# Kernel tuning notes

Measured on AMD Instinct MI355X. Metric: run time of the kernel, lower is better.

Reference implementation:

```python
"""Hybrid decoder trunk: DEPTH layers of a macaron hybrid block whose token-mixing width is split
into two parallel head groups (Hymba style): a native-sparse-attention group (compressed /
selected / sliding-window branches with ALiBi) and an HGRN2 gated-linear-recurrence group.

Input : x (BATCH, SEQ, D_MODEL) float32 plus per-layer parameters (stacked on a leading DEPTH axis).
Output: (BATCH, SEQ, D_MODEL) float32, after a final RMSNorm.
"""
import jax, jax.numpy as jnp
from jax import lax
import numpy as np

D_MODEL = 1024
BATCH = 4
SEQ = 4096
DEPTH = 2

D_MIX = D_MODEL
EPS = 1e-6
NEG = -1e30
FORCE = 1e6
F_FLOOR = 1e-30
NSA_HEADS = 8
NSA_KV_GROUPS = 2
NSA_HD = 64
CMP_LEN = 32
CMP_STRIDE = 16
CMP_HID = 256
SEL_BLOCK = 64
SEL_TOPK = 16
SEL_QBLOCK = 32
WINDOW = 512
WIN_QBLOCK = 128
HG_HEADS = 4
HG_DK = 128
HG_DV = 128
HG_CHUNK = 64
D_FF = 2752

NSA_WIDTH = NSA_HEADS * NSA_HD
HG_WIDTH = HG_HEADS * HG_DV
KV_W = NSA_KV_GROUPS * NSA_HD
IN_SIZES = (NSA_WIDTH, KV_W, KV_W, KV_W, KV_W, KV_W, KV_W, NSA_HEADS * 3,
            HG_HEADS * HG_DK, HG_HEADS * HG_DK, HG_WIDTH, HG_WIDTH)
IN_COLS = sum(IN_SIZES)
IN_SPLITS = tuple(int(v) for v in np.cumsum(IN_SIZES)[:-1])


def rms_norm(x, g):
    xf = x.astype(jnp.float32)
    y = xf * lax.rsqrt(jnp.mean(xf * xf, axis=-1, keepdims=True) + EPS)
    return (y * g.astype(jnp.float32)).astype(x.dtype)


def swiglu(x, w_gu, w_down):
    gate, up = jnp.split(x @ w_gu, 2, axis=-1)
    return (jax.nn.silu(gate) * up) @ w_down


def alibi_slopes(n):
    return jnp.asarray([2.0 ** (-8.0 * (i + 1) / n) for i in range(n)], dtype=jnp.float32)


def compress(kv, pos_emb, w1, w2):
    B, S, G, dk = kv.shape
    chunks = kv.reshape(B, S // CMP_STRIDE, CMP_STRIDE, G, dk)
    blocks = jnp.concatenate([chunks[:, :-1], chunks[:, 1:]], axis=2) + pos_emb[:, None, :]
    nb = blocks.shape[1]
    flat = blocks.transpose(0, 1, 3, 2, 4).reshape(B, nb, G, CMP_LEN * dk)
    return jax.nn.gelu(flat @ w1) @ w2


def nsa_group(q, k_c, v_c, k_s, v_s, k_w, v_w, gate_logits,
              cmp_pos_k, cmp_pos_v, cmp_k_w1, cmp_k_w2, cmp_v_w1, cmp_v_w2):
    B, S = q.shape[:2]
    G, Hg, dk = NSA_KV_GROUPS, NSA_HEADS // NSA_KV_GROUPS, NSA_HD
    scale = dk ** -0.5
    slopes = alibi_slopes(NSA_HEADS).reshape(G, Hg)
    q5 = q.reshape(B, S, G, Hg, dk)
    kv4 = lambda t: t.reshape(B, S, G, dk)
    pos = jnp.arange(S, dtype=jnp.int32)

    kc = compress(kv4(k_c), cmp_pos_k, cmp_k_w1, cmp_k_w2)
    vc = compress(kv4(v_c), cmp_pos_v, cmp_v_w1, cmp_v_w2)
    nb = kc.shape[1]
    blk_end = jnp.arange(nb, dtype=jnp.int32) * CMP_STRIDE + (CMP_LEN - 1)
    dist_c = pos[:, None] - blk_end[None, :]
    s_c = jnp.einsum('bsgnd,bcgd->bsgnc', q5, kc).astype(jnp.float32) * scale
    s_c = s_c - slopes[:, :, None] * dist_c.astype(jnp.float32)[:, None, None, :]
    s_c = jnp.where((dist_c >= 0)[:, None, None, :], s_c, NEG)
    p_c = jax.nn.softmax(s_c, axis=-1)
    p_c = jnp.where((pos >= CMP_LEN - 1)[:, None, None, None], p_c, 0.0)
    o_cmp = jnp.einsum('bsgnc,bcgd->bsgnd', p_c.astype(vc.dtype), vc)

    imp = p_c.sum(axis=3)
    padded = jnp.pad(imp, ((0, 0), (0, 0), (0, 0), (1, 1)))
    chunk_imp = padded[..., :-1] + padded[..., 1:]
    ns = S // SEL_BLOCK
    p_slc = chunk_imp.reshape(B, S, G, ns, SEL_BLOCK // CMP_STRIDE).sum(-1)
    blk = jnp.arange(ns, dtype=jnp.int32)
    cur = pos // SEL_BLOCK
    forced = (blk[None] == 0) | (blk[None] == cur[:, None]) | (blk[None] == cur[:, None] - 1)
    causal = blk[None] * SEL_BLOCK <= pos[:, None]
    score = jnp.where(forced[:, None], FORCE, jnp.where(causal[:, None], p_slc, NEG))
    n_sel = min(SEL_TOPK, ns)
    _, sel_idx = lax.top_k(score, n_sel)

    k_blocks = kv4(k_s).reshape(B, ns, SEL_BLOCK, G, dk).transpose(0, 3, 1, 2, 4)
    v_blocks = kv4(v_s).reshape(B, ns, SEL_BLOCK, G, dk).transpose(0, 3, 1, 2, 4)
    nq = S // SEL_QBLOCK
    b_ix = jnp.arange(B)[:, None, None, None]
    g_ix = jnp.arange(G)[None, None, :, None]
    l_ar = jnp.arange(SEL_BLOCK, dtype=jnp.int32)

    def sel_step(args):
        qb, idx, qi = args
        kg = k_blocks[b_ix, g_ix, idx]
        vg = v_blocks[b_ix, g_ix, idx]
        s = jnp.einsum('btgnd,btgkld->btgnkl', qb, kg).astype(jnp.float32) * scale
        qpos = qi * SEL_QBLOCK + jnp.arange(SEL_QBLOCK, dtype=jnp.int32)
        kpos = idx[..., None] * SEL_BLOCK + l_ar
        dist = qpos[None, :, None, None, None] - kpos
        s = s - slopes[None, None, :, :, None, None] * dist.astype(jnp.float32)[:, :, :, None]
        s = jnp.where((dist >= 0)[:, :, :, None], s, NEG)
        p = jax.nn.softmax(s.reshape(s.shape[:4] + (-1,)), axis=-1).reshape(s.shape)
        return jnp.einsum('btgnkl,btgkld->btgnd', p.astype(vg.dtype), vg)

    o_sel = lax.map(sel_step, (q5.reshape(B, nq, SEL_QBLOCK, G, Hg, dk).swapaxes(0, 1),
                               sel_idx.reshape(B, nq, SEL_QBLOCK, G, n_sel).swapaxes(0, 1),
                               jnp.arange(nq, dtype=jnp.int32)))
    o_sel = o_sel.swapaxes(0, 1).reshape(B, S, G, Hg, dk)

    nwq = S // WIN_QBLOCK
    n_kb = WINDOW // WIN_QBLOCK + 1
    kw_len = n_kb * WIN_QBLOCK

    def band(t):
        tp = jnp.pad(kv4(t), ((0, 0), (WINDOW, 0), (0, 0), (0, 0)))
        tp = tp.reshape(B, nwq + WINDOW // WIN_QBLOCK, WIN_QBLOCK, G, dk)
        return jnp.concatenate([tp[:, j:j + nwq] for j in range(n_kb)], axis=2).swapaxes(0, 1)

    def win_step(args):
        qb, kb, vb, qi = args
        s = jnp.einsum('btgnd,bkgd->btgnk', qb, kb).astype(jnp.float32) * scale
        qpos = qi * WIN_QBLOCK + jnp.arange(WIN_QBLOCK, dtype=jnp.int32)
        kpos = qi * WIN_QBLOCK - WINDOW + jnp.arange(kw_len, dtype=jnp.int32)
        dist = qpos[:, None] - kpos[None, :]
        valid = (dist >= 0) & (dist < WINDOW) & (kpos >= 0)[None, :]
        s = s - slopes[None, None, :, :, None] * dist.astype(jnp.float32)[None, :, None, None, :]
        s = jnp.where(valid[None, :, None, None, :], s, NEG)
        p = jax.nn.softmax(s, axis=-1)
        return jnp.einsum('btgnk,bkgd->btgnd', p.astype(vb.dtype), vb)

    o_win = lax.map(win_step, (q5.reshape(B, nwq, WIN_QBLOCK, G, Hg, dk).swapaxes(0, 1),
                               band(k_w), band(v_w), jnp.arange(nwq, dtype=jnp.int32)))
    o_win = o_win.swapaxes(0, 1).reshape(B, S, G, Hg, dk)

    g = jax.nn.sigmoid(gate_logits.astype(jnp.float32)).reshape(B, S, G, Hg, 3)
    o = (g[..., 0:1] * o_cmp.astype(jnp.float32) + g[..., 1:2] * o_sel.astype(jnp.float32)
         + g[..., 2:3] * o_win.astype(jnp.float32))
    return o.reshape(B, S, NSA_WIDTH).astype(q.dtype)


def hgrn2_group(q, f_logit, i_in, g_in, lower_bound, out_norm):
    B, S = q.shape[:2]
    H, dk, dv, C = HG_HEADS, HG_DK, HG_DV, HG_CHUNK
    qf = jax.nn.silu(q.astype(jnp.float32)).reshape(B, S, H, dk)
    lb = lower_bound.astype(jnp.float32)
    z = f_logit.astype(jnp.float32)
    f = lb + (1.0 - lb) * jax.nn.sigmoid(z)
    logf = jnp.log(jnp.maximum(f, F_FLOOR)).reshape(B, S, H, dk)
    kf = ((1.0 - lb) * jax.nn.sigmoid(-z)).reshape(B, S, H, dk)
    vf = i_in.astype(jnp.float32).reshape(B, S, H, dv)
    nc = S // C
    to_chunks = lambda t: t.reshape(B, nc, C, H, t.shape[-1]).transpose(1, 0, 3, 2, 4)
    tril = jnp.tril(jnp.ones((C, C), dtype=bool))

    def step(state, inp):
        qc, kc, vc, lf = inp
        b = jnp.cumsum(lf, axis=2)
        decay = b[:, :, :, None, :] - b[:, :, None, :, :]
        decay = jnp.exp(jnp.where(tril[:, :, None], decay, NEG))
        a = jnp.einsum('bhtd,bhtsd,bhsd->bhts', qc, decay, kc)
        o_intra = jnp.einsum('bhts,bhsv->bhtv', a, vc)
        o_inter = jnp.einsum('bhtd,bhdv->bhtv', qc * jnp.exp(b), state)
        b_last = b[:, :, -1]
        new_state = (jnp.exp(b_last)[..., None] * state
                     + jnp.einsum('bhsd,bhsv->bhdv', kc * jnp.exp(b_last[:, :, None] - b), vc))
        return new_state, o_intra + o_inter

    state0 = jnp.zeros((B, H, dk, dv), jnp.float32)
    _, o = lax.scan(step, state0, (to_chunks(qf), to_chunks(kf), to_chunks(vf), to_chunks(logf)))
    o = o.transpose(1, 0, 3, 2, 4).reshape(B, S, H, dv)
    o = o * lax.rsqrt(jnp.mean(o * o, axis=-1, keepdims=True) + EPS) * out_norm.astype(jnp.float32)
    o = o.reshape(B, S, HG_WIDTH) * jax.nn.silu(g_in.astype(jnp.float32))
    return o.astype(q.dtype)


def hybrid_mixer(h, w_in, cmp_pos_k, cmp_pos_v, cmp_k_w1, cmp_k_w2, cmp_v_w1, cmp_v_w2,
                 lower_bound, hg_norm, w_out):
    parts = jnp.split(h @ w_in, IN_SPLITS, axis=-1)
    nq, k_c, v_c, k_s, v_s, k_w, v_w, gl, hq, hf, hi, hg = parts
    o_nsa = nsa_group(nq, k_c, v_c, k_s, v_s, k_w, v_w, gl,
                      cmp_pos_k, cmp_pos_v, cmp_k_w1, cmp_k_w2, cmp_v_w1, cmp_v_w2)
    o_hg = hgrn2_group(hq, hf, hi, hg, lower_bound, hg_norm)
    return jnp.concatenate([o_nsa, o_hg], axis=-1) @ w_out


def setup_inputs(seed: int = 0) -> dict:
    key = jax.random.key(seed)
    ks = jax.random.split(key, 20)
    nrm = lambda k, shape, s: jax.random.normal(k, shape, jnp.float32) * s
    gain = lambda k, shape: 1.0 + 0.02 * jax.random.normal(k, shape, jnp.float32)
    L = DEPTH
    return {
        "x": jax.random.normal(ks[0], (BATCH, SEQ, D_MODEL), jnp.float32),
        "ffn1_norm": gain(ks[1], (L, D_MODEL)),
        "ffn1_w_gu": nrm(ks[2], (L, D_MODEL, 2 * D_FF), D_MODEL ** -0.5),
        "ffn1_w_down": nrm(ks[3], (L, D_FF, D_MODEL), D_FF ** -0.5),
        "mix_norm": gain(ks[4], (L, D_MODEL)),
        "w_in": nrm(ks[5], (L, D_MODEL, IN_COLS), D_MODEL ** -0.5),
        "cmp_pos_k": nrm(ks[6], (L, CMP_LEN, NSA_HD), 0.02),
        "cmp_pos_v": nrm(ks[7], (L, CMP_LEN, NSA_HD), 0.02),
        "cmp_k_w1": nrm(ks[8], (L, CMP_LEN * NSA_HD, CMP_HID), (CMP_LEN * NSA_HD) ** -0.5),
        "cmp_k_w2": nrm(ks[9], (L, CMP_HID, NSA_HD), CMP_HID ** -0.5),
        "cmp_v_w1": nrm(ks[10], (L, CMP_LEN * NSA_HD, CMP_HID), (CMP_LEN * NSA_HD) ** -0.5),
        "cmp_v_w2": nrm(ks[11], (L, CMP_HID, NSA_HD), CMP_HID ** -0.5),
        "hgrn_lower_bound": nrm(ks[12], (L, HG_HEADS * HG_DK), 0.1),
        "hgrn_out_norm": gain(ks[13], (L, HG_DV)),
        "w_out": nrm(ks[14], (L, D_MIX, D_MODEL), D_MIX ** -0.5),
        "ffn2_norm": gain(ks[15], (L, D_MODEL)),
        "ffn2_w_gu": nrm(ks[16], (L, D_MODEL, 2 * D_FF), D_MODEL ** -0.5),
        "ffn2_w_down": nrm(ks[17], (L, D_FF, D_MODEL), D_FF ** -0.5),
        "final_norm": gain(ks[18], (D_MODEL,)),
    }


def reference(x, ffn1_norm, ffn1_w_gu, ffn1_w_down, mix_norm, w_in, cmp_pos_k, cmp_pos_v,
              cmp_k_w1, cmp_k_w2, cmp_v_w1, cmp_v_w2, hgrn_lower_bound, hgrn_out_norm, w_out,
              ffn2_norm, ffn2_w_gu, ffn2_w_down, final_norm):
    lb_sm = jax.nn.softmax(hgrn_lower_bound.astype(jnp.float32), axis=0)
    lower_bounds = jnp.cumsum(lb_sm, axis=0) - lb_sm[0]
    h = x
    for l in range(DEPTH):
        h = h + 0.5 * swiglu(rms_norm(h, ffn1_norm[l]), ffn1_w_gu[l], ffn1_w_down[l])
        h = h + hybrid_mixer(rms_norm(h, mix_norm[l]), w_in[l], cmp_pos_k[l], cmp_pos_v[l],
                             cmp_k_w1[l], cmp_k_w2[l], cmp_v_w1[l], cmp_v_w2[l],
                             lower_bounds[l], hgrn_out_norm[l], w_out[l])
        h = h + 0.5 * swiglu(rms_norm(h, ffn2_norm[l]), ffn2_w_gu[l], ffn2_w_down[l])
    return rms_norm(h, final_norm)
```

## Files before the change

kernel.hip:

```cpp
#include <hip/hip_runtime.h>
#include <hip/hip_cooperative_groups.h>
#include <cstdio>
#include <cstdint>
namespace cg = cooperative_groups;
namespace pg8 {
#define PG8_LAS __attribute__((address_space(3)))
typedef unsigned short bf16_t;
typedef short bf16x8 __attribute__((ext_vector_type(8)));
typedef float f32x4 __attribute__((ext_vector_type(4)));
typedef unsigned u32x4 __attribute__((ext_vector_type(4)));
constexpr int BM = 256, BK = 64, HALF = 128, HTB = HALF * BK * 2  , STAGE_BYTES = 8 * HTB, NXCD = 8, WGM = 8;

__host__ __device__ __forceinline__ int lds_byte(int r, int c) { const int st = (r >> 4) * 2 + (c >> 5), rr = r & 15, cc = c & 31, ob = rr * 64 + cc * 2; return st * 1024 + (ob ^ (((ob >> 9) & 1) << 5)); }
__host__ __device__ __forceinline__ void stage_rc(int b, int& R, int& C) { const int st = b / 1024, sb = b % 1024, swz = sb ^ (((sb >> 9) & 1) << 5); R = (st >> 1) * 16 + swz / 64; C = (st & 1) * 32 + (swz % 64) / 2; }
__host__ __device__ __forceinline__ int perm32(int rho) { const int n = rho >> 4, i = rho & 15; return 8 * (i >> 2) + 4 * n + (i & 3); }

struct Unit { int pm, pn; };
struct Gemm { const bf16_t* A; const bf16_t* Bt; int M, N, K; };

struct StaticOrder {
    int nM, nN, nwg, G, c;
    __host__ __device__ void init(int M, int N, int G_, int c_) { nM = M / BM; nN = N / BM; nwg = nM * nN; G = G_; c = c_; }
    __host__ __device__ bool next(int i, Unit& u) const {
        const long L = (long)i * G + c; if (L >= nwg) return false;
        int wgid = (int)L; { const int q = nwg / NXCD, r = nwg % NXCD, xcd = wgid % NXCD, off = wgid / NXCD; wgid = (xcd < r ? xcd * (q + 1) : r * (q + 1) + (xcd - r) * q) + off; }
        const int nig = WGM * nN, gid = wgid / nig, fm = gid * WGM, gsz = (nM - fm) < WGM ? (nM - fm) : WGM;
        u.pm = fm + ((wgid % nig) % gsz); u.pn = (wgid % nig) / gsz; return true;
    }
    __device__ __forceinline__ void a_ready(const Unit&) const {}
    __device__ __forceinline__ void done(const Unit&) const {}
};

__device__ __forceinline__ unsigned cvt_pk_bf16(float lo, float hi) { unsigned r; asm volatile("v_cvt_pk_bf16_f32 %0, %1, %2" : "=v"(r) : "v"(lo), "v"(hi)); return r; }
template <class Epi, class Sched, bool ALIGN_EPI = false, bool SP2 = false>
__device__ __forceinline__ void gemm_phase(PG8_LAS unsigned char* lds, const Gemm g, const Sched& S, const Epi& E) {
    int tid_l = threadIdx.x; asm volatile("" : "+v"(tid_l)); const int tid = tid_l, wid = __builtin_amdgcn_readfirstlane(tid >> 6), lane = tid & 63, wr = wid >> 2, wc = wid & 3, fr = lane & 15, fq = lane >> 4;
    const int K = g.K, nt = K / BK;
    unsigned voffA[2], voffB[2];
#pragma unroll
    for (int i = 0; i < 2; ++i) { int R, C; stage_rc(tid * 16 + i * 8192, R, C); const int Rb = Epi::PERM ? ((R & ~31) + perm32(R & 31)) : R;
        voffA[i] = (unsigned)(R * K + C) * 2u; voffB[i] = (unsigned)(Rb * K + C) * 2u; }
    const size_t kstep = (size_t)(BK * 2);
    const size_t hstep = (size_t)HALF * K * 2;
    const size_t tstep = 2 * hstep;
    const unsigned ldsw = (unsigned)wid * 1024u;
    const int aoff = lds_byte(wr * 64 + fr, fq * 8), boff = lds_byte(wc * 32 + fr, fq * 8);
#define PG8_SA(b, h) (((b) * 2 + (h)) * HTB)
#define PG8_SB(b, h) ((4 + (b) * 2 + (h)) * HTB)
#define PG8_STAGE(bufoff, gbase, voff) do { _Pragma("unroll") for (int _i = 0; _i < 2; ++_i) \
        __builtin_amdgcn_global_load_lds((const unsigned*)((const char*)(gbase) + (voff)[_i]), (PG8_LAS unsigned*)(lds + (bufoff) + ldsw + _i * 8192), 16, 0, 0); } while (0)
#define PG8_LDA(dst, b, h) do { _Pragma("unroll") for (int m = 0; m < 4; ++m) _Pragma("unroll") for (int k = 0; k < 2; ++k) dst[m][k] = *(const PG8_LAS bf16x8*)(lds + PG8_SA(b, h) + aoff + m * 2048 + k * 1024); } while (0)
#define PG8_LDB(dst, b, h) do { _Pragma("unroll") for (int n = 0; n < 2; ++n) _Pragma("unroll") for (int k = 0; k < 2; ++k) dst[n][k] = *(const PG8_LAS bf16x8*)(lds + PG8_SB(b, h) + boff + n * 2048 + k * 1024); } while (0)
#define PG8_MMA(ai, bj, At, Bt) do { __builtin_amdgcn_s_setprio(1); _Pragma("unroll") for (int m = 0; m < 4; ++m) _Pragma("unroll") for (int n = 0; n < 2; ++n) _Pragma("unroll") for (int k = 0; k < 2; ++k) \
        acc[ai][bj][m][n] = __builtin_amdgcn_mfma_f32_16x16x32_bf16(Bt[n][k], At[m][k], acc[ai][bj][m][n], 0, 0, 0); __builtin_amdgcn_s_setprio(0); } while (0)
#define PG8_WAIT_V(n) asm volatile("s_waitcnt vmcnt(" #n ")" ::: "memory")
#define PG8_WAIT_L(n) asm volatile("s_waitcnt lgkmcnt(" #n ")" ::: "memory")
#define PG8_BAR __builtin_amdgcn_s_barrier()
#define PG8_SCHED __builtin_amdgcn_sched_barrier(0)
    Unit cur, nxt; int ui = 0;
    if (!S.next(0, cur)) return;
    f32x4 acc[2][2][4][2];
#pragma unroll
    for (int a = 0; a < 2; ++a)
#pragma unroll
        for (int b = 0; b < 2; ++b)
#pragma unroll
            for (int m = 0; m < 4; ++m)
#pragma unroll
                for (int n = 0; n < 2; ++n) acc[a][b][m][n] = (f32x4){0.f, 0.f, 0.f, 0.f};
    bf16x8 At[4][2], B0[2][2], B1[2][2];
    const char* cA = (const char*)g.A + (size_t)cur.pm * tstep; const char* cB = (const char*)g.Bt + (size_t)cur.pn * tstep;
    S.a_ready(cur);
    if constexpr (SP2) {
        PG8_STAGE(PG8_SB(0, 0), cB, voffB); PG8_STAGE(PG8_SB(0, 1), cB + hstep, voffB); PG8_STAGE(PG8_SA(0, 0), cA, voffA); PG8_STAGE(PG8_SA(0, 1), cA + hstep, voffA);
        if (wr == 1) PG8_BAR;
        PG8_WAIT_V(2); PG8_BAR;
        PG8_STAGE(PG8_SB(1, 0), cB + kstep, voffB); PG8_STAGE(PG8_SA(1, 0), cA + kstep, voffA); PG8_STAGE(PG8_SB(1, 1), cB + hstep + kstep, voffB);
        PG8_WAIT_V(6); PG8_BAR;
    } else {
        PG8_STAGE(PG8_SB(0, 0), cB, voffB); PG8_STAGE(PG8_SA(0, 0), cA, voffA); PG8_STAGE(PG8_SB(0, 1), cB + hstep, voffB); PG8_STAGE(PG8_SA(0, 1), cA + hstep, voffA);
        if (wr == 1) PG8_BAR;
        PG8_WAIT_V(4); PG8_BAR;
        PG8_STAGE(PG8_SB(1, 0), cB + kstep, voffB); PG8_STAGE(PG8_SA(1, 0), cA + kstep, voffA); PG8_STAGE(PG8_SB(1, 1), cB + hstep + kstep, voffB);
        PG8_WAIT_V(6); PG8_BAR;
    }
    for (;;) {
        const bool has_next = S.next(ui + 1, nxt);
        const char* nA = has_next ? (const char*)g.A + (size_t)nxt.pm * tstep : cA; const char* nB = has_next ? (const char*)g.Bt + (size_t)nxt.pn * tstep : cB;
        for (int t = 0; t < nt; t += 2) {
            const bool last = (t == nt - 2);
            const char* a1 = cA + (size_t)(t + 1) * kstep;
            const char* a2 = last ? nA : cA + (size_t)(t + 2) * kstep; const char* b2 = last ? nB : cB + (size_t)(t + 2) * kstep;
            const char* a3 = a2 + kstep; const char* b3 = b2 + kstep;
            if (last && has_next) S.a_ready(nxt);
            if constexpr (SP2) {
            PG8_LDB(B0, 0, 0); PG8_LDB(B1, 0, 1); PG8_SCHED; PG8_LDA(At, 0, 0); PG8_STAGE(PG8_SA(1, 1), a1 + hstep, voffA);
            PG8_WAIT_V(8); PG8_WAIT_L(0); PG8_BAR; PG8_MMA(0, 0, At, B0); PG8_MMA(0, 1, At, B1); PG8_BAR; PG8_SCHED;
            PG8_LDA(At, 0, 1); PG8_STAGE(PG8_SB(0, 0), b2, voffB); PG8_STAGE(PG8_SB(0, 1), b2 + hstep, voffB); PG8_STAGE(PG8_SA(0, 0), a2, voffA);
            PG8_WAIT_V(8); PG8_WAIT_L(0); PG8_BAR; PG8_MMA(1, 0, At, B0); PG8_MMA(1, 1, At, B1); PG8_BAR; PG8_SCHED;
            PG8_LDB(B0, 1, 0); PG8_LDB(B1, 1, 1); PG8_SCHED; PG8_LDA(At, 1, 0); PG8_STAGE(PG8_SA(0, 1), a2 + hstep, voffA);
            PG8_WAIT_V(8); PG8_WAIT_L(0); PG8_BAR; PG8_MMA(0, 0, At, B0); PG8_MMA(0, 1, At, B1); PG8_BAR; PG8_SCHED;
            PG8_LDA(At, 1, 1); PG8_STAGE(PG8_SB(1, 0), b3, voffB); PG8_STAGE(PG8_SB(1, 1), b3 + hstep, voffB); PG8_STAGE(PG8_SA(1, 0), a3, voffA);
            PG8_WAIT_V(8); PG8_WAIT_L(0); PG8_BAR; PG8_MMA(1, 0, At, B0); PG8_MMA(1, 1, At, B1); PG8_BAR; PG8_SCHED;
            } else {
            PG8_LDB(B0, 0, 0); PG8_SCHED; PG8_LDA(At, 0, 0); PG8_STAGE(PG8_SA(1, 1), a1 + hstep, voffA);
            PG8_WAIT_L(8); PG8_BAR; PG8_WAIT_L(0); PG8_MMA(0, 0, At, B0); PG8_BAR; PG8_SCHED;
            PG8_LDB(B1, 0, 1); PG8_STAGE(PG8_SB(0, 0), b2, voffB);
            PG8_BAR; PG8_WAIT_L(0); PG8_MMA(0, 1, At, B1); PG8_BAR;
            PG8_LDA(At, 0, 1); PG8_STAGE(PG8_SA(0, 0), a2, voffA);
            PG8_BAR; PG8_WAIT_L(0); PG8_MMA(1, 0, At, B0); PG8_BAR; PG8_SCHED;
            PG8_STAGE(PG8_SB(0, 1), b2 + hstep, voffB);
            PG8_WAIT_V(6); PG8_BAR; PG8_MMA(1, 1, At, B1); PG8_BAR;
            PG8_LDB(B0, 1, 0); PG8_SCHED; PG8_LDA(At, 1, 0); PG8_STAGE(PG8_SA(0, 1), a2 + hstep, voffA);
            PG8_WAIT_L(8); PG8_BAR; PG8_WAIT_L(0); PG8_MMA(0, 0, At, B0); PG8_BAR; PG8_SCHED;
            PG8_LDB(B1, 1, 1); PG8_STAGE(PG8_SB(1, 0), b3, voffB);
            PG8_BAR; PG8_WAIT_L(0); PG8_MMA(0, 1, At, B1); PG8_BAR;
            PG8_LDA(At, 1, 1); PG8_STAGE(PG8_SA(1, 0), a3, voffA);
            PG8_BAR; PG8_WAIT_L(0); PG8_MMA(1, 0, At, B0); PG8_BAR; PG8_SCHED;
            PG8_STAGE(PG8_SB(1, 1), b3 + hstep, voffB);
            PG8_WAIT_V(6); PG8_BAR; PG8_MMA(1, 1, At, B1); PG8_BAR;
            }
        }
        if constexpr (ALIGN_EPI) { if (wr == 0) PG8_BAR; }
        if constexpr (!Epi::AFTER_DRAIN) { E(acc, cur, wr, wc, fr, fq); S.done(cur); }
        if (!has_next) break;
#pragma unroll
        for (int a = 0; a < 2; ++a)
#pragma unroll
            for (int b = 0; b < 2; ++b)
#pragma unroll
                for (int m = 0; m < 4; ++m)
#pragma unroll
                    for (int n = 0; n < 2; ++n) acc[a][b][m][n] = (f32x4){0.f, 0.f, 0.f, 0.f};
        cur = nxt; cA = nA; cB = nB; ++ui;
        if constexpr (ALIGN_EPI) { if (wr == 1) PG8_BAR; }
    }
    PG8_WAIT_V(0);
    if constexpr (!ALIGN_EPI) { if (wr == 0) PG8_BAR; }
    PG8_BAR;
    if constexpr (Epi::AFTER_DRAIN) { E.fused(acc, cur, wr, wc, fr, fq, lds, wid, lane); S.done(cur); }
#undef PG8_SA
#undef PG8_SB
#undef PG8_STAGE
#undef PG8_LDA
#undef PG8_LDB
#undef PG8_MMA
#undef PG8_WAIT_V
#undef PG8_WAIT_L
#undef PG8_BAR
#undef PG8_SCHED
}
}

#define LAS __attribute__((address_space(3)))
typedef unsigned short bf16;
typedef short bf16x8 __attribute__((ext_vector_type(8)));
typedef short s16x4 __attribute__((ext_vector_type(4)));
typedef float f32x4 __attribute__((ext_vector_type(4)));
typedef float f32x2 __attribute__((ext_vector_type(2)));
typedef float f32x16 __attribute__((ext_vector_type(16)));
typedef unsigned u32x4 __attribute__((ext_vector_type(4)));
typedef unsigned u32x2 __attribute__((ext_vector_type(2)));

constexpr int T = 16384, SEQ = 4096, DM = 1024, FF = 2752, FFP = 2816, NGU = 5632, NIN = 3584, NINSRC = 3352;
constexpr int PW = 2816, FW = 544;
constexpr float EPS = 1e-6f, LOG2E = 1.4426950408889634f, NEGB = -1e30f;
constexpr int PC_Q = 0, PC_KC = 512, PC_VC = 640, PC_KS = 768, PC_VS = 896, PC_KW = 1024, PC_VW = 1152, PC_HQ = 1280, PC_HI = 1792, PC_HG = 2304;
constexpr int FC_HF = 0, FC_GATE = 512;

constexpr size_t MiB = 1u << 20;
constexpr size_t W_GU1 = 0, W_DN1 = 11 * MiB, W_IN = W_DN1 + 5 * MiB + MiB / 2, W_OUT = W_IN + 7 * MiB, W_GU2 = W_OUT + 2 * MiB, W_DN2 = W_GU2 + 11 * MiB,
                 W_C1K = W_DN2 + 5 * MiB + MiB / 2, W_C1V = W_C1K + MiB, W_C2K = W_C1V + MiB, W_C2V = W_C2K + 32768;
constexpr size_t WS_SSQ = 45 * MiB, WS_KC = 46 * MiB, WS_VC = WS_KC + 262144, WS_DC = WS_VC + 262144, WS_CB = 47 * MiB, WS_LB = WS_CB + 32768;
constexpr size_t WS_HB = 49 * MiB, WS_MIX = 81 * MiB, WS_P = 113 * MiB, WS_F = 201 * MiB, WS_QG = 235 * MiB, WS_END = 251 * MiB;
constexpr size_t WS_BAR = WS_LB + 4096;
static_assert(W_C2V + 32768 <= WS_SSQ, "weights fit");
constexpr int LDS_BYTES = 147456;

__device__ __forceinline__ unsigned pk_bf16(float lo, float hi) {
    typedef __bf16 b2 __attribute__((ext_vector_type(2)));
    f32x2 v = {lo, hi}; b2 b = __builtin_convertvector(v, b2); return __builtin_bit_cast(unsigned, b);
}
__device__ __forceinline__ float bflo(unsigned u) { return __uint_as_float(u << 16); }
__device__ __forceinline__ float bfhi(unsigned u) { return __uint_as_float(u & 0xffff0000u); }
__device__ __forceinline__ float fexp2(float x) { return __builtin_amdgcn_exp2f(x); }
__device__ __forceinline__ float fexp(float x) { return __builtin_amdgcn_exp2f(x * LOG2E); }
__device__ __forceinline__ float frcp(float x) { return __builtin_amdgcn_rcpf(x); }
__device__ __forceinline__ float sigmoidf_(float x) { return frcp(1.0f + fexp(-x)); }
__device__ __forceinline__ float siluf_(float x) { return x * sigmoidf_(x); }
__device__ __forceinline__ float gelu_tanh(float x) { const float u = 0.7978845608028654f * (x + 0.044715f * x * x * x); return x * sigmoidf_(2.0f * u); }
__device__ __forceinline__ float wave_sum(float v) {
#pragma unroll
    for (int o = 1; o < 64; o <<= 1) v += __shfl_xor(v, o);
    return v;
}
__device__ __forceinline__ f32x4 mfma16(bf16x8 a, bf16x8 b, f32x4 c) { return __builtin_amdgcn_mfma_f32_16x16x32_bf16(a, b, c, 0, 0, 0); }
__device__ __forceinline__ f32x16 mfma32(bf16x8 a, bf16x8 b, f32x16 c) { return __builtin_amdgcn_mfma_f32_32x32x16_bf16(a, b, c, 0, 0, 0); }
__device__ __forceinline__ float rstd_from(const f32x4 a) { return 1.0f / sqrtf(((a[0] + a[1]) + (a[2] + a[3])) * (1.0f / DM) + EPS); }
__device__ __forceinline__ float rstd_of(const float* ssq, int row) { return rstd_from(*(const f32x4*)(ssq + (unsigned)(row * 4))); }

namespace pg8 {
struct EpiGU {
    static constexpr bool PERM = true, AFTER_DRAIN = false;
    bf16_t* act; const float* ssq;
    __device__ __forceinline__ void operator()(const f32x4 (&acc)[2][2][4][2], const Unit& u, int wr, int wc, int fr, int fq) const {
        int row0 = u.pm * BM + wr * 64 + fr; asm volatile("" : "+v"(row0)); const int col = u.pn * 128 + wc * 32 + 8 * fq;
        float rsv[2][4];
#pragma unroll
        for (int ai = 0; ai < 2; ++ai)
#pragma unroll
            for (int m = 0; m < 4; ++m) rsv[ai][m] = rstd_of(ssq, row0 + ai * HALF + m * 16);
#pragma unroll
        for (int ai = 0; ai < 2; ++ai)
#pragma unroll
            for (int m = 0; m < 4; ++m) {
                const int row = row0 + ai * HALF + m * 16; const float rs = rsv[ai][m];
                float a[8];
#pragma unroll
                for (int n = 0; n < 2; ++n)
#pragma unroll
                    for (int i = 0; i < 4; ++i) { const float g = acc[ai][0][m][n][i] * rs, up = acc[ai][1][m][n][i] * rs; a[n * 4 + i] = siluf_(g) * up; }
                u32x4 w; w.x = pk_bf16(a[0], a[1]); w.y = pk_bf16(a[2], a[3]); w.z = pk_bf16(a[4], a[5]); w.w = pk_bf16(a[6], a[7]);
                *(u32x4*)(act + (unsigned)(row * FFP + col)) = w;
                asm volatile("" ::: "memory");
            }
    }
};
struct EpiIN {
    static constexpr bool PERM = true, AFTER_DRAIN = false;
    bf16_t* P; float* F; const float* ssq;
    __device__ __forceinline__ void operator()(const f32x4 (&acc)[2][2][4][2], const Unit& u, int wr, int wc, int fr, int fq) const {
        int row0 = u.pm * BM + wr * 64 + fr; asm volatile("" : "+v"(row0)); const int pn = u.pn;
        const bool isf = (pn == 7 || pn == 8 || pn == 13);
        const int pbase = (pn < 7 ? 256 * pn : 256 * (pn - 2)); const float sc = pn < 2 ? 0.125f * LOG2E : 1.0f;
        const int fbase = (pn == 13) ? 512 : 256 * (pn - 7);
        float rsv[2][4];
#pragma unroll
        for (int ai = 0; ai < 2; ++ai)
#pragma unroll
            for (int m = 0; m < 4; ++m) rsv[ai][m] = rstd_of(ssq, row0 + ai * HALF + m * 16) * sc;
#pragma unroll
        for (int ai = 0; ai < 2; ++ai)
#pragma unroll
            for (int m = 0; m < 4; ++m) {
                const int row = row0 + ai * HALF + m * 16; const float rs = rsv[ai][m];
#pragma unroll
                for (int bj = 0; bj < 2; ++bj) {
                    const int c = bj * HALF + wc * 32 + 8 * fq;
                    const f32x4 v0 = acc[ai][bj][m][0] * rs, v1 = acc[ai][bj][m][1] * rs;
                    if (isf) {
                        if (pn != 13 || c < 32) { float* d = F + (unsigned)(row * FW + fbase + c); *(f32x4*)d = v0; *(f32x4*)(d + 4) = v1; }
                    } else {
                        u32x4 w; w.x = pk_bf16(v0[0], v0[1]); w.y = pk_bf16(v0[2], v0[3]); w.z = pk_bf16(v1[0], v1[1]); w.w = pk_bf16(v1[2], v1[3]);
                        *(u32x4*)(P + (unsigned)(row * PW + pbase + c)) = w;
                    }
                }
                asm volatile("" ::: "memory");
            }
    }
};
struct EpiRES {
    static constexpr bool PERM = false, AFTER_DRAIN = true;
    const float* hsrc; float* h; bf16_t* hb; float* ssq; float alpha;
    __device__ __forceinline__ void fused(f32x4 (&acc)[2][2][4][2], const Unit& u, int wr, int wc, int fr, int fq, PG8_LAS unsigned char* lds, int wid, int lane) const {
        int row0 = u.pm * BM + wr * 64 + fr; asm volatile("" : "+v"(row0)); const int col0 = u.pn * BM + wc * 32 + 4 * fq;
        PG8_LAS float* part = (PG8_LAS float*)lds;
#pragma unroll
        for (int ai = 0; ai < 2; ++ai) {
            f32x4 pre[4][2][2];
#pragma unroll
            for (int m = 0; m < 4; ++m)
#pragma unroll
                for (int bj = 0; bj < 2; ++bj)
#pragma unroll
                    for (int n = 0; n < 2; ++n) pre[m][bj][n] = *(const f32x4*)(hsrc + (unsigned)((row0 + ai * HALF + m * 16) * DM + col0 + bj * HALF + n * 16));
#pragma unroll
            for (int m = 0; m < 4; ++m) {
                const int row = row0 + ai * HALF + m * 16; float sq = 0.f;
#pragma unroll
                for (int bj = 0; bj < 2; ++bj)
#pragma unroll
                    for (int n = 0; n < 2; ++n) {
                        const unsigned off = (unsigned)(row * DM + col0 + bj * HALF + n * 16);
                        const f32x4 o = pre[m][bj][n] + acc[ai][bj][m][n] * alpha;
                        *(f32x4*)(h + off) = o;
                        u32x2 w; w.x = pk_bf16(o[0], o[1]); w.y = pk_bf16(o[2], o[3]); *(u32x2*)(hb + off) = w;
                        sq += (o[0] * o[0] + o[1] * o[1]) + (o[2] * o[2] + o[3] * o[3]);
                    }
                sq += __shfl_xor(sq, 16); sq += __shfl_xor(sq, 32);
                if (fq == 0) part[(ai * HALF + wr * 64 + m * 16 + fr) * 4 + wc] = sq;
            }
            asm volatile("" ::: "memory");
        }
        asm volatile("s_waitcnt lgkmcnt(0)" ::: "memory"); __builtin_amdgcn_s_barrier(); asm volatile("" ::: "memory");
        const int t = wid * 64 + lane;
        if (t < 256) { const f32x4 p4 = *(const PG8_LAS f32x4*)(part + t * 4); ssq[(unsigned)((u.pm * BM + t) * 4 + u.pn)] = (p4[0] + p4[1]) + (p4[2] + p4[3]); }
        asm volatile("s_waitcnt lgkmcnt(0)" ::: "memory"); __builtin_amdgcn_s_barrier(); asm volatile("" ::: "memory");
    }
};
}

__device__ __forceinline__ int map_col(int mode, int n, int N) {
    if (mode == 0) return n < N ? n : -1;
    if (mode == 1) { const int t = n >> 8, r = n & 255, c = 128 * t + (r & 127); return c < FF ? (r < 128 ? c : FF + c) : -1; }
    if (n < 1280) return n;
    if (n < 3328) return n + 24;
    if (n < 3352) return 1280 + (n - 3328);
    return -1;
}
__device__ __forceinline__ void conv_item(const float* W, int K, int N, const float* gain, bf16* WT, int KP, int mode, LAS float* scr, int item, int lane) {
    const int kblks = KP >> 6, nb = item / kblks, kb = item - nb * kblks, k0 = 64 * kb, n0 = 64 * nb;
    const int l16 = lane & 15, kq = lane >> 4;
    const int src = map_col(mode, n0 + 4 * l16, N);
    f32x4 v[16];
#pragma unroll
    for (int i = 0; i < 16; ++i) {
        const int k = k0 + 4 * i + kq;
        v[i] = (f32x4){0.f, 0.f, 0.f, 0.f};
        if (src >= 0 && k < K) { v[i] = *(const f32x4*)(W + (size_t)k * N + src); if (gain) v[i] = v[i] * gain[k]; }
    }
#pragma unroll
    for (int i = 0; i < 16; ++i) {
        LAS float* d = scr + (4 * i + kq) * 65 + 4 * l16;
        d[0] = v[i][0]; d[1] = v[i][1]; d[2] = v[i][2]; d[3] = v[i][3];
    }
    asm volatile("s_waitcnt lgkmcnt(0)" ::: "memory");
    const int c = lane & 7;
#pragma unroll
    for (int j = 0; j < 8; ++j) {
        const int n = (lane >> 3) + 8 * j; const LAS float* s = scr + (8 * c) * 65 + n;
        u32x4 o; o.x = pk_bf16(s[0 * 65], s[1 * 65]); o.y = pk_bf16(s[2 * 65], s[3 * 65]); o.z = pk_bf16(s[4 * 65], s[5 * 65]); o.w = pk_bf16(s[6 * 65], s[7 * 65]);
        *(u32x4*)(WT + (size_t)(n0 + n) * KP + k0 + 8 * c) = o;
    }
    asm volatile("s_waitcnt lgkmcnt(0)" ::: "memory");
}

struct Args { const float* in[19]; float* out; unsigned char* ws; int ph_lo, ph_hi; };

__device__ __forceinline__ void prologue(const Args& A, unsigned char* ws, int layer, LAS unsigned char* lds, int tid, int wave, int lane) {
    LAS float* scr = (LAS float*)(lds + wave * 16640);
    const int gw = blockIdx.x * 8 + wave, NGW = gridDim.x * 8;
    constexpr int I_GU = (NGU / 64) * (DM / 64), I_DN = (DM / 64) * (FFP / 64), I_IN = (NIN / 64) * (DM / 64), I_OUT = (DM / 64) * (DM / 64), I_C1 = (256 / 64) * (2048 / 64), I_C2 = (64 / 64) * (256 / 64);
    constexpr int NITEMS = 2 * I_GU + 2 * I_DN + I_IN + I_OUT + 2 * I_C1 + 2 * I_C2;
    const size_t lgu = (size_t)layer * DM * 2 * FF, ldn = (size_t)layer * FF * DM;
    for (int it = gw; it < NITEMS; it += NGW) {
        int r = it;
        if (r < I_GU) { conv_item(A.in[2] + lgu, DM, 2 * FF, A.in[1] + layer * DM, (bf16*)(ws + W_GU1), DM, 1, scr, r, lane); continue; } r -= I_GU;
        if (r < I_GU) { conv_item(A.in[16] + lgu, DM, 2 * FF, A.in[15] + layer * DM, (bf16*)(ws + W_GU2), DM, 1, scr, r, lane); continue; } r -= I_GU;
        if (r < I_DN) { conv_item(A.in[3] + ldn, FF, DM, nullptr, (bf16*)(ws + W_DN1), FFP, 0, scr, r, lane); continue; } r -= I_DN;
        if (r < I_DN) { conv_item(A.in[17] + ldn, FF, DM, nullptr, (bf16*)(ws + W_DN2), FFP, 0, scr, r, lane); continue; } r -= I_DN;
        if (r < I_IN) { conv_item(A.in[5] + (size_t)layer * DM * NINSRC, DM, NINSRC, A.in[4] + layer * DM, (bf16*)(ws + W_IN), DM, 2, scr, r, lane); continue; } r -= I_IN;
        if (r < I_OUT) { conv_item(A.in[14] + (size_t)layer * DM * DM, DM, DM, nullptr, (bf16*)(ws + W_OUT), DM, 0, scr, r, lane); continue; } r -= I_OUT;
        if (r < I_C1) { conv_item(A.in[8] + (size_t)layer * 2048 * 256, 2048, 256, nullptr, (bf16*)(ws + W_C1K), 2048, 0, scr, r, lane); continue; } r -= I_C1;
        if (r < I_C1) { conv_item(A.in[10] + (size_t)layer * 2048 * 256, 2048, 256, nullptr, (bf16*)(ws + W_C1V), 2048, 0, scr, r, lane); continue; } r -= I_C1;
        if (r < I_C2) { conv_item(A.in[9] + (size_t)layer * 256 * 64, 256, 64, nullptr, (bf16*)(ws + W_C2K), 256, 0, scr, r, lane); continue; } r -= I_C2;
        conv_item(A.in[11] + (size_t)layer * 256 * 64, 256, 64, nullptr, (bf16*)(ws + W_C2V), 256, 0, scr, r, lane);
    }
    if (layer == 0) {
        bf16* hb = (bf16*)(ws + WS_HB); float* ssq = (float*)(ws + WS_SSQ); const float* x = A.in[0];
        for (int row = gw; row < T; row += NGW) {
            const f32x4* xr = (const f32x4*)(x + (size_t)row * DM) + lane; float s = 0.f;
            u32x2* o = (u32x2*)(hb + (size_t)row * DM) + lane;
#pragma unroll
            for (int j = 0; j < 4; ++j) { const f32x4 v = xr[64 * j]; s += (v[0] * v[0] + v[1] * v[1]) + (v[2] * v[2] + v[3] * v[3]); u32x2 w; w.x = pk_bf16(v[0], v[1]); w.y = pk_bf16(v[2], v[3]); o[64 * j] = w; }
            s = wave_sum(s);
            if (lane < 4) ssq[(size_t)row * 4 + lane] = lane == 0 ? s : 0.f;
        }
    }
    __syncthreads();
    const int bx = (int)gridDim.x - 1 - (int)blockIdx.x;
    if (bx < 32) {
        const int kv = bx & 1, part = bx >> 1;
        const float* pos = A.in[kv == 0 ? 6 : 7] + (size_t)layer * 2048; const float* w1 = A.in[kv == 0 ? 8 : 10] + (size_t)layer * 2048 * 256;
        const int n = tid & 255, half = tid >> 8; float s = 0.f;
        const int j0 = part * 128 + half * 64;
#pragma unroll 16
        for (int j = j0; j < j0 + 64; ++j) s += pos[j] * w1[(size_t)j * 256 + n];
        LAS float* red = (LAS float*)(lds + 8 * 16640);
        if (half) red[n] = s;
        __syncthreads();
        if (!half) ((float*)(ws + WS_CB))[(part * 2 + kv) * 256 + n] = s + red[n];
    } else if (bx == 32) {
        const float* lbp = A.in[12]; float v = 0.f;
        if (layer == 1) { const float a0 = lbp[tid], a1 = lbp[512 + tid]; v = 1.0f / (1.0f + expf(a0 - a1)); }
        ((float*)(ws + WS_LB))[tid] = v;
    }
}

__device__ __forceinline__ void compress_item(unsigned char* ws, int ci, LAS unsigned char* lds, int tid, int wave, int lane) {
    asm volatile("" : "+v"(tid)); lane = tid & 63;
    const int kv = ci >> 6, r0 = (ci & 63) * 32, rr = lane & 15, quad = lane >> 4;
    const bf16* P = (const bf16*)(ws + WS_P); const bf16* w1t = (const bf16*)(ws + (kv ? W_C1V : W_C1K)); const bf16* w2t = (const bf16*)(ws + (kv ? W_C2V : W_C2K));
    const float* cb = (const float*)(ws + WS_CB) + kv * 256;
    LAS bf16* HID = (LAS bf16*)lds;
    const bf16* ap[2]; const bf16* bp[2];
#pragma unroll
    for (int i = 0; i < 2; ++i) {
        const int r = r0 + 16 * i + rr, b = r >> 9, nb = (r >> 1) & 255, g = r & 1;
        ap[i] = P + (size_t)(b * SEQ + nb * 16) * PW + PC_KC + kv * 128 + g * 64 + 8 * quad;
        bp[i] = w1t + (size_t)(32 * wave + 16 * i + rr) * 2048 + 8 * quad;
    }
    const int nbmax_tok = T - 1;
    f32x4 acc[2][2];
#pragma unroll
    for (int i = 0; i < 2; ++i)
#pragma unroll
        for (int j = 0; j < 2; ++j) acc[i][j] = (f32x4){0.f, 0.f, 0.f, 0.f};
    __syncthreads();
#pragma unroll 4
    for (int ks = 0; ks < 64; ++ks) {
        const int l = ks >> 1, dd = 32 * (ks & 1);
        bf16x8 a[2], b[2];
#pragma unroll
        for (int i = 0; i < 2; ++i) {
            const int r = r0 + 16 * i + rr, bb = r >> 9, nb = (r >> 1) & 255;
            int tok = bb * SEQ + nb * 16 + l; const int back = tok > nbmax_tok ? tok - nbmax_tok : 0;
            a[i] = *(const bf16x8*)(ap[i] + (size_t)l * PW + dd - (size_t)back * PW);
            b[i] = *(const bf16x8*)(bp[i] + 32 * ks);
        }
#pragma unroll
        for (int i = 0; i < 2; ++i)
#pragma unroll
            for (int j = 0; j < 2; ++j) acc[i][j] = mfma16(a[i], b[j], acc[i][j]);
    }
#pragma unroll
    for (int i = 0; i < 2; ++i)
#pragma unroll
        for (int j = 0; j < 2; ++j) {
            const int n = 32 * wave + 16 * j + rr; float bias = 0.f;
#pragma unroll
            for (int pp = 0; pp < 16; ++pp) bias += cb[pp * 512 + n];
#pragma unroll
            for (int e = 0; e < 4; ++e) { const int row = 16 * i + 4 * quad + e; HID[row * 264 + n] = (bf16)(pk_bf16(gelu_tanh(acc[i][j][e] + bias), 0.f) & 0xffffu); }
        }
    __syncthreads();
    {
        const int rti = wave >> 2, cti = wave & 3; f32x4 o = (f32x4){0.f, 0.f, 0.f, 0.f};
#pragma unroll
        for (int ks = 0; ks < 8; ++ks) {
            const bf16x8 a = *(const LAS bf16x8*)(HID + (16 * rti + rr) * 264 + 32 * ks + 8 * quad);
            const bf16x8 b = *(const bf16x8*)(w2t + (size_t)(16 * cti + rr) * 256 + 32 * ks + 8 * quad);
            o = mfma16(a, b, o);
        }
        bf16* dst = (bf16*)(ws + (kv ? WS_VC : WS_KC));
#pragma unroll
        for (int e = 0; e < 4; ++e) {
            const int r = r0 + 16 * rti + 4 * quad + e, b = r >> 9, nb = (r >> 1) & 255, g = r & 1;
            dst[((size_t)(b * 2 + g) * 256 + nb) * 64 + 16 * cti + rr] = nb == 255 ? (bf16)0 : (bf16)(pk_bf16(o[e], 0.f) & 0xffffu);
        }
    }
}

__device__ __forceinline__ void hg_step1(unsigned char* ws, int item, LAS unsigned char* lds, int tid, int wave, int lane) {
    asm volatile("" : "+v"(tid)); lane = tid & 63;
    const int ch = item & 63, bh = item >> 6, h = bh & 3, b = bh >> 2, tok0 = b * SEQ + ch * 64;
    bf16* P = (bf16*)(ws + WS_P); const float* F = (const float*)(ws + WS_F); bf16* MIX = (bf16*)(ws + WS_MIX); bf16* S = (bf16*)(ws + WS_HB);
    float* DC = (float*)(ws + WS_DC); const float* LB = (const float*)(ws + WS_LB);
    LAS float* Bc = (LAS float*)lds;
    LAS float* TOT = (LAS float*)(lds + 33792);
    LAS bf16* Qh = (LAS bf16*)(lds + 35840);
    LAS bf16* Kh = (LAS bf16*)(lds + 53248);
    LAS bf16* KgT = (LAS bf16*)(lds + 70656);
    LAS bf16* VT = (LAS bf16*)(lds + 89088);
    LAS bf16* Am = (LAS bf16*)(lds + 107520);
    const int rr = lane & 15, quad = lane >> 4;
    __syncthreads();
#pragma unroll
    for (int i = 0; i < 4; ++i) {
        const int qi = tid + 512 * i, t = qi >> 5, d = (qi & 31) * 4;
        const f32x4 z = *(const f32x4*)(F + (size_t)(tok0 + t) * FW + FC_HF + h * 128 + d);
        const f32x4 lb = *(const f32x4*)(LB + h * 128 + d);
        f32x4 lf;
#pragma unroll
        for (int e = 0; e < 4; ++e) { const float f = lb[e] + (1.0f - lb[e]) * sigmoidf_(z[e]); lf[e] = __logf(fmaxf(f, 1e-30f)); }
        *(LAS f32x4*)(Bc + t * 132 + d) = lf;
    }
    __syncthreads();
    {
        const int d = tid & 127, part = tid >> 7; float run = 0.f;
#pragma unroll
        for (int t = 0; t < 16; ++t) { run += Bc[(16 * part + t) * 132 + d]; Bc[(16 * part + t) * 132 + d] = run; }
        TOT[part * 128 + d] = run;
        __syncthreads();
        float off = 0.f;
        for (int p = 0; p < part; ++p) off += TOT[p * 128 + d];
        if (part > 0) {
#pragma unroll
            for (int t = 0; t < 16; ++t) Bc[(16 * part + t) * 132 + d] += off;
        }
    }
    __syncthreads();
#pragma unroll
    for (int i = 0; i < 4; ++i) {
        const int qi = tid + 512 * i, t = qi >> 5, d = (qi & 31) * 4;
        const f32x4 z = *(const f32x4*)(F + (size_t)(tok0 + t) * FW + FC_HF + h * 128 + d);
        const f32x4 lb = *(const f32x4*)(LB + h * 128 + d);
        bf16* prow = P + (size_t)(tok0 + t) * PW + h * 128 + d;
        const u32x2 hq = *(const u32x2*)(prow + PC_HQ), hi = *(const u32x2*)(prow + PC_HI);
        const f32x4 bb = *(const LAS f32x4*)(Bc + t * 132 + d), mm = *(const LAS f32x4*)(Bc + 31 * 132 + d), bl = *(const LAS f32x4*)(Bc + 63 * 132 + d);
        const float qv[4] = {bflo(hq.x), bfhi(hq.x), bflo(hq.y), bfhi(hq.y)};
        float qh[4], kh[4], qg[4], kg[4];
#pragma unroll
        for (int e = 0; e < 4; ++e) {
            const float qs = siluf_(qv[e]), kf = (1.0f - lb[e]) * sigmoidf_(-z[e]);
            qh[e] = qs * fexp(bb[e] - mm[e]); kh[e] = kf * fexp(mm[e] - bb[e]); qg[e] = qs * fexp(bb[e]); kg[e] = kf * fexp(bl[e] - bb[e]);
        }
        u32x2 w; w.x = pk_bf16(qh[0], qh[1]); w.y = pk_bf16(qh[2], qh[3]); *(LAS u32x2*)(Qh + t * 136 + d) = w;
        w.x = pk_bf16(kh[0], kh[1]); w.y = pk_bf16(kh[2], kh[3]); *(LAS u32x2*)(Kh + t * 136 + d) = w;
        w.x = pk_bf16(qg[0], qg[1]); w.y = pk_bf16(qg[2], qg[3]); *(u32x2*)((bf16*)(ws + WS_QG) + (size_t)(tok0 + t) * 512 + h * 128 + d) = w;
        const unsigned k01 = pk_bf16(kg[0], kg[1]), k23 = pk_bf16(kg[2], kg[3]);
        KgT[(d + 0) * 72 + t] = (bf16)(k01 & 0xffffu); KgT[(d + 1) * 72 + t] = (bf16)(k01 >> 16); KgT[(d + 2) * 72 + t] = (bf16)(k23 & 0xffffu); KgT[(d + 3) * 72 + t] = (bf16)(k23 >> 16);
        VT[(d + 0) * 72 + t] = (bf16)(hi.x & 0xffffu); VT[(d + 1) * 72 + t] = (bf16)(hi.x >> 16); VT[(d + 2) * 72 + t] = (bf16)(hi.y & 0xffffu); VT[(d + 3) * 72 + t] = (bf16)(hi.y >> 16);
        if (t == 63) { f32x4 dcv;
#pragma unroll
            for (int e = 0; e < 4; ++e) dcv[e] = fexp(bl[e]);
            *(f32x4*)(DC + (size_t)item * 128 + d) = dcv; }
    }
    __syncthreads();
    {
        const int ti = wave >> 1;
#pragma unroll
        for (int q = 0; q < 2; ++q) {
            const int si = (wave & 1) * 2 + q; f32x4 acc = (f32x4){0.f, 0.f, 0.f, 0.f};
            if (si <= ti) {
#pragma unroll
                for (int ks = 0; ks < 4; ++ks) {
                    const bf16x8 a = *(const LAS bf16x8*)(Qh + (16 * ti + rr) * 136 + 32 * ks + 8 * quad);
                    const bf16x8 bq = *(const LAS bf16x8*)(Kh + (16 * si + rr) * 136 + 32 * ks + 8 * quad);
                    acc = mfma16(a, bq, acc);
                }
            }
#pragma unroll
            for (int e = 0; e < 4; ++e) { const int t = 16 * ti + 4 * quad + e, s = 16 * si + rr; const float v = (s <= t) ? acc[e] : 0.f; Am[t * 72 + s] = (bf16)(pk_bf16(v, 0.f) & 0xffffu); }
        }
    }
    __syncthreads();
    {
        const int ti = wave & 3;
#pragma unroll
        for (int q = 0; q < 4; ++q) {
            const int vi = (wave >> 2) * 4 + q; f32x4 acc = (f32x4){0.f, 0.f, 0.f, 0.f};
#pragma unroll
            for (int ks = 0; ks < 2; ++ks) {
                const bf16x8 a = *(const LAS bf16x8*)(VT + (16 * vi + rr) * 72 + 32 * ks + 8 * quad);
                const bf16x8 bq = *(const LAS bf16x8*)(Am + (16 * ti + rr) * 72 + 32 * ks + 8 * quad);
                acc = mfma16(a, bq, acc);
            }
            u32x2 w; w.x = pk_bf16(acc[0], acc[1]); w.y = pk_bf16(acc[2], acc[3]);
            *(u32x2*)(MIX + (size_t)(tok0 + 16 * ti + rr) * DM + 512 + h * 128 + 16 * vi + 4 * quad) = w;
        }
#pragma unroll
        for (int vi = 0; vi < 8; ++vi) {
            f32x4 acc = (f32x4){0.f, 0.f, 0.f, 0.f};
#pragma unroll
            for (int ks = 0; ks < 2; ++ks) {
                const bf16x8 a = *(const LAS bf16x8*)(KgT + (16 * wave + rr) * 72 + 32 * ks + 8 * quad);
                const bf16x8 bq = *(const LAS bf16x8*)(VT + (16 * vi + rr) * 72 + 32 * ks + 8 * quad);
                acc = mfma16(a, bq, acc);
            }
            u32x2 w; w.x = pk_bf16(acc[0], acc[1]); w.y = pk_bf16(acc[2], acc[3]);
            *(u32x2*)(S + (size_t)item * 16384 + (16 * vi + rr) * 128 + 16 * wave + 4 * quad) = w;
        }
    }
}
__device__ __forceinline__ void hg_scan(unsigned char* ws, int tid, bool dummy = false) {
    bf16* S = (bf16*)(ws + WS_HB); const float* DC = (const float*)(ws + WS_DC);
    for (int gt = blockIdx.x * 512 + tid; gt < 131072; gt += gridDim.x * 512) {
        const int bh = gt >> 13, e = (gt & 8191) * 2, d = e & 127;
        float s0 = 0.f, s1 = 0.f;
        unsigned* p = (unsigned*)(S + (size_t)bh * 64 * 16384 + e); const float* dc = DC + (size_t)bh * 64 * 128 + d;
        unsigned sv[16]; f32x2 dv[16];
#pragma unroll
        for (int j = 0; j < 16; ++j) { sv[j] = p[(size_t)j * 8192]; dv[j] = *(const f32x2*)(dc + j * 128); }
#pragma unroll 1
        for (int cb = 0; cb < 4; ++cb) {
            unsigned nsv[16]; f32x2 ndv[16];
            if (cb < 3) {
#pragma unroll
                for (int j = 0; j < 16; ++j) { nsv[j] = p[(size_t)(16 * cb + 16 + j) * 8192]; ndv[j] = *(const f32x2*)(dc + (16 * cb + 16 + j) * 128); }
            }
#pragma unroll
            for (int j = 0; j < 16; ++j) {
                if (!dummy || s0 == 12345.678f) p[(size_t)(16 * cb + j) * 8192] = pk_bf16(s0, s1);
                s0 = dv[j][0] * s0 + bflo(sv[j]); s1 = dv[j][1] * s1 + bfhi(sv[j]);
            }
            if (cb < 3) {
#pragma unroll
                for (int j = 0; j < 16; ++j) { sv[j] = nsv[j]; dv[j] = ndv[j]; }
            }
        }
    }
}
__device__ __forceinline__ void hg_step3(unsigned char* ws, const float* onorm, int item, LAS unsigned char* lds, int tid, int wave, int lane, bool scratch_out = false) {
    asm volatile("" : "+v"(tid)); lane = tid & 63;
    const int ch = item & 63, bh = item >> 6, h = bh & 3, b = bh >> 2, tok0 = b * SEQ + ch * 64;
    const bf16* P = (const bf16*)(ws + WS_P); bf16* MIX = (bf16*)(ws + WS_MIX); const bf16* S = (const bf16*)(ws + WS_HB) + (size_t)item * 16384;
    LAS float* red = (LAS float*)lds;
    const int rr = lane & 15, quad = lane >> 4, ti = wave & 3, vh = wave >> 2, t = 16 * ti + rr, tok = tok0 + t;
    bf16x8 bq[4];
#pragma unroll
    for (int ks = 0; ks < 4; ++ks) bq[ks] = *(const bf16x8*)((const bf16*)(ws + WS_QG) + (size_t)tok * 512 + h * 128 + 32 * ks + 8 * quad);
    f32x4 o[4]; float sq = 0.f;
#pragma unroll
    for (int q = 0; q < 4; ++q) {
        const int vi = 4 * vh + q; f32x4 acc = (f32x4){0.f, 0.f, 0.f, 0.f};
#pragma unroll
        for (int ks = 0; ks < 4; ++ks) { const bf16x8 a = *(const bf16x8*)(S + (16 * vi + rr) * 128 + 32 * ks + 8 * quad); acc = mfma16(a, bq[ks], acc); }
        const u32x2 oi = *(const u32x2*)(MIX + (size_t)tok * DM + 512 + h * 128 + 16 * vi + 4 * quad);
        acc[0] += bflo(oi.x); acc[1] += bfhi(oi.x); acc[2] += bflo(oi.y); acc[3] += bfhi(oi.y);
        o[q] = acc; sq += (acc[0] * acc[0] + acc[1] * acc[1]) + (acc[2] * acc[2] + acc[3] * acc[3]);
    }
    sq += __shfl_xor(sq, 16); sq += __shfl_xor(sq, 32);
    __syncthreads();
    if (quad == 0) red[vh * 64 + t] = sq;
    __syncthreads();
    const float rs = 1.0f / sqrtf((red[t] + red[64 + t]) * (1.0f / 128.0f) + EPS);
#pragma unroll
    for (int q = 0; q < 4; ++q) {
        const int v = 16 * (4 * vh + q) + 4 * quad;
        const f32x4 on = *(const f32x4*)(onorm + v);
        const u32x2 g = *(const u32x2*)(P + (size_t)tok * PW + PC_HG + h * 128 + v);
        const float r0 = o[q][0] * rs * on[0] * siluf_(bflo(g.x)), r1 = o[q][1] * rs * on[1] * siluf_(bfhi(g.x)), r2 = o[q][2] * rs * on[2] * siluf_(bflo(g.y)), r3 = o[q][3] * rs * on[3] * siluf_(bfhi(g.y));
        u32x2 w; w.x = pk_bf16(r0, r1); w.y = pk_bf16(r2, r3);
        if (scratch_out) *(u32x2*)((bf16*)(ws + WS_F) + (size_t)tok * (FW * 2) + h * 128 + v) = w;
        else *(u32x2*)(MIX + (size_t)tok * DM + 512 + h * 128 + v) = w;
    }
}

template <int MODE>
__device__ __forceinline__ void nsa_scores(f32x16& p0, f32x16& p1, const LAS unsigned char* Kt, const bf16* qptr, int lane, float base, float sl2) {
    constexpr float STR = (MODE == 0) ? 16.f : 1.f;
    bf16x8 qf[4];
#pragma unroll
    for (int ks = 0; ks < 4; ++ks) qf[ks] = *(const bf16x8*)(qptr + 16 * ks);
    const LAS unsigned char* kb = Kt + (lane & 31) * 144 + (lane >> 5) * 16;
    const float b1 = base + sl2 * (32.f * STR);
#pragma unroll
    for (int r = 0; r < 16; ++r) { const float c = (float)((r & 3) + 8 * (r >> 2)) * STR; p0[r] = sl2 * c + base; p1[r] = sl2 * c + b1; }
#pragma unroll
    for (int ks = 0; ks < 4; ++ks) {
        const bf16x8 a0 = *(const LAS bf16x8*)(kb + ks * 32), a1 = *(const LAS bf16x8*)(kb + 32 * 144 + ks * 32);
        p0 = mfma32(a0, qf[ks], p0); p1 = mfma32(a1, qf[ks], p1);
    }
}
template <int MODE>
__device__ __forceinline__ void nsa_mask(f32x16& p0, f32x16& p1, float d0) {
    constexpr float STR = (MODE == 0) ? 16.f : 1.f;
#pragma unroll
    for (int r = 0; r < 16; ++r) {
        const float c0 = (float)((r & 3) + 8 * (r >> 2)) * STR, c1 = c0 + 32.f * STR;
        bool v0 = d0 >= c0, v1 = d0 >= c1;
        if (MODE == 2) { v0 = v0 && (d0 - c0) < 512.f; v1 = v1 && (d0 - c1) < 512.f; }
        p0[r] = v0 ? p0[r] : -INFINITY; p1[r] = v1 ? p1[r] : -INFINITY;
    }
}
__device__ __forceinline__ void nsa_softmax_pv(f32x16& p0, f32x16& p1, const LAS unsigned char* Vt, int vpitch, float& m, float& l, f32x16 (&oT)[2], int lane) {
    float mx = fmaxf(p0[0], p1[0]);
#pragma unroll
    for (int r = 1; r < 16; ++r) mx = fmaxf(mx, fmaxf(p0[r], p1[r]));
    mx = fmaxf(mx, __shfl_xor(mx, 32));
    const float mn = fmaxf(m, mx);
    if (__any(mn != m)) {
        const float alpha = fexp2(m - mn); l *= alpha;
#pragma unroll
        for (int r = 0; r < 16; ++r) { oT[0][r] *= alpha; oT[1][r] *= alpha; }
        m = mn;
    }
    float ps = 0.f;
#pragma unroll
    for (int r = 0; r < 16; ++r) { p0[r] = fexp2(p0[r] - mn); p1[r] = fexp2(p1[r] - mn); ps += p0[r] + p1[r]; }
    l += ps;
    const int hi = lane >> 5;
    const LAS unsigned char* vb = Vt + (lane & 31) * vpitch + hi * 8;
#pragma unroll
    for (int s = 0; s < 4; ++s) {
        bf16x8 bp;
        {
            const f32x16& pp = (s < 2) ? p0 : p1; const int o = 8 * (s & 1);
            const unsigned w0 = pk_bf16(pp[o + 0], pp[o + 1]), w1 = pk_bf16(pp[o + 2], pp[o + 3]), w2 = pk_bf16(pp[o + 4], pp[o + 5]), w3 = pk_bf16(pp[o + 6], pp[o + 7]);
            const u32x4 wv = {w0, w1, w2, w3}; bp = __builtin_bit_cast(bf16x8, wv);
        }
#pragma unroll
        for (int dt = 0; dt < 2; ++dt) {
            const u32x2 lo = *(const LAS u32x2*)(vb + dt * 32 * vpitch + s * 32), hi8 = *(const LAS u32x2*)(vb + dt * 32 * vpitch + s * 32 + 16);
            const u32x4 av = {lo.x, lo.y, hi8.x, hi8.y};
            oT[dt] = mfma32(__builtin_bit_cast(bf16x8, av), bp, oT[dt]);
        }
    }
}

__device__ __forceinline__ void nsa_load_kv(const bf16* P, int tokb, int kcol, int vcol, int tid, u32x4& kr, u32x4& vr) {
    const int row = tid >> 3, ch = tid & 7; const bf16* p = P + (size_t)(tokb + row) * PW + ch * 8;
    kr = *(const u32x4*)(p + kcol); vr = *(const u32x4*)(p + vcol);
}
__device__ __forceinline__ void nsa_store_kv(LAS unsigned char* Kt, LAS unsigned char* Vt, int tid, const u32x4& kr, const u32x4& vr) {
    const int row = tid >> 3, ch = tid & 7;
    *(LAS u32x4*)(Kt + row * 144 + ch * 16) = kr;
    LAS bf16* v = (LAS bf16*)Vt + (ch * 8) * 72 + row;
    v[0 * 72] = (bf16)(vr.x & 0xffffu); v[1 * 72] = (bf16)(vr.x >> 16); v[2 * 72] = (bf16)(vr.y & 0xffffu); v[3 * 72] = (bf16)(vr.y >> 16);
    v[4 * 72] = (bf16)(vr.z & 0xffffu); v[5 * 72] = (bf16)(vr.z >> 16); v[6 * 72] = (bf16)(vr.w & 0xffffu); v[7 * 72] = (bf16)(vr.w >> 16);
}

template <int MODE>
__device__ __forceinline__ void nsa_branch(const bf16* P, unsigned long long blocks, int b, int g, int qt, int qpos, float sl2, unsigned long long mymask, const bf16* qf,
                                           LAS unsigned char* lds, int tid, int lane, float& m, float& l, f32x16 (&oT)[2]) {
    const int kcol = (MODE == 1 ? PC_KS : PC_KW) + g * 64, vcol = (MODE == 1 ? PC_VS : PC_VW) + g * 64;
    u32x4 kr, vr; int it = 0;
    int j = blocks ? __builtin_ctzll(blocks) : 0;
    if (blocks) nsa_load_kv(P, b * SEQ + 64 * j, kcol, vcol, tid, kr, vr);
    while (blocks) {
        blocks &= blocks - 1;
        LAS unsigned char* Kt = lds + (it & 1) * 18432; LAS unsigned char* Vt = Kt + 9216;
        nsa_store_kv(Kt, Vt, tid, kr, vr);
        const int jc = j;
        if (blocks) { j = __builtin_ctzll(blocks); nsa_load_kv(P, b * SEQ + 64 * j, kcol, vcol, tid, kr, vr); }
        __syncthreads();
        f32x16 p0, p1;
        const float d0 = (float)(qpos - 64 * jc - 4 * (lane >> 5));
        const bool ok = (MODE == 2) || ((mymask >> jc) & 1ull);
        nsa_scores<MODE>(p0, p1, Kt, qf, lane, ok ? -sl2 * d0 : -INFINITY, sl2);
        if (jc == qt || (MODE == 2 && jc == qt - 8)) nsa_mask<MODE>(p0, p1, d0);
        nsa_softmax_pv(p0, p1, Vt, 144, m, l, oT, lane);
        ++it;
    }
}

__device__ __forceinline__ void nsa_tile(unsigned char* ws, int b, int g, int qt, LAS unsigned char* lds, int tid, int wave, int lane) {
    asm volatile("" : "+v"(tid)); lane = tid & 63;
    const bf16* P = (const bf16*)(ws + WS_P); const float* F = (const float*)(ws + WS_F); bf16* MIX = (bf16*)(ws + WS_MIX);
    const int hh = wave & 3, head = g * 4 + hh, s0 = qt * 64, qpos = s0 + (wave >> 2) * 32 + (lane & 31), tok = b * SEQ + qpos, hi = lane >> 5;
    const float sl2 = exp2f(-(float)(head + 1)) * LOG2E;
    LAS unsigned char* KC = lds; LAS unsigned char* VCT = lds + 36864;
    LAS unsigned* PSLC = (LAS unsigned*)(lds + 70656); LAS unsigned long long* SELM = (LAS unsigned long long*)(lds + 87040); LAS unsigned long long* UM = (LAS unsigned long long*)(lds + 87552);
    __syncthreads();
    {
        const bf16* kc = (const bf16*)(ws + WS_KC) + (size_t)(b * 2 + g) * 256 * 64; const bf16* vc = (const bf16*)(ws + WS_VC) + (size_t)(b * 2 + g) * 256 * 64;
#pragma unroll
        for (int i = 0; i < 4; ++i) {
            const int ci = tid + 512 * i, row = ci >> 3, ch = ci & 7;
            const u32x4 kr = *(const u32x4*)(kc + row * 64 + ch * 8), vr = *(const u32x4*)(vc + row * 64 + ch * 8);
            *(LAS u32x4*)(KC + row * 144 + ch * 16) = kr;
            LAS bf16* v = (LAS bf16*)VCT + (ch * 8) * 264 + row;
            v[0 * 264] = (bf16)(vr.x & 0xffffu); v[1 * 264] = (bf16)(vr.x >> 16); v[2 * 264] = (bf16)(vr.y & 0xffffu); v[3 * 264] = (bf16)(vr.y >> 16);
            v[4 * 264] = (bf16)(vr.z & 0xffffu); v[5 * 264] = (bf16)(vr.z >> 16); v[6 * 264] = (bf16)(vr.w & 0xffffu); v[7 * 264] = (bf16)(vr.w >> 16);
        }
#pragma unroll
        for (int i = 0; i < 8; ++i) PSLC[tid + 512 * i] = 0u;
    }
    const bf16* qf = P + (size_t)tok * PW + PC_Q + head * 64 + 8 * hi;
    const float g0 = sigmoidf_(F[(size_t)tok * FW + FC_GATE + head * 3 + 0]), g1 = sigmoidf_(F[(size_t)tok * FW + FC_GATE + head * 3 + 1]), g2 = sigmoidf_(F[(size_t)tok * FW + FC_GATE + head * 3 + 2]);
    f32x16 outa[2];
    __syncthreads();
    const int cmin = (s0 - 31) >> 4;
    const int cmax = (s0 + 32) >> 4, nblk = (cmax >> 6) + 1 > 4 ? 4 : (cmax >> 6) + 1;
    {
        float m = NEGB, l = 0.f; f32x16 oT[2];
#pragma unroll
        for (int r = 0; r < 16; ++r) { oT[0][r] = 0.f; oT[1][r] = 0.f; }
        for (int blk = 0; blk < nblk; ++blk) {
            f32x16 p0, p1;
            const float d0 = (float)(qpos - 31 - 16 * (64 * blk + 4 * hi));
            nsa_scores<0>(p0, p1, KC + blk * 64 * 144, qf, lane, -sl2 * d0, sl2);
            if (64 * blk + 63 > cmin) nsa_mask<0>(p0, p1, d0);
            nsa_softmax_pv(p0, p1, VCT + blk * 128, 528, m, l, oT, lane);
        }
        l += __shfl_xor(l, 32);
        const float il = l > 0.f ? 1.0f / l : 0.f, sc = g0 * il;
#pragma unroll
        for (int r = 0; r < 16; ++r) { outa[0][r] = oT[0][r] * sc; outa[1][r] = oT[1][r] * sc; }
        LAS unsigned* prow = PSLC + ((wave >> 2) * 32 + (lane & 31)) * 64;
        for (int blk = 0; blk < nblk; ++blk) {
            f32x16 p0, p1;
            const float d0 = (float)(qpos - 31 - 16 * (64 * blk + 4 * hi));
            nsa_scores<0>(p0, p1, KC + blk * 64 * 144, qf, lane, -sl2 * d0, sl2);
            if (64 * blk + 63 > cmin) nsa_mask<0>(p0, p1, d0);
#pragma unroll
            for (int t2 = 0; t2 < 2; ++t2)
#pragma unroll
                for (int gq = 0; gq < 4; ++gq) {
                    const f32x16& pp = t2 ? p1 : p0; float e[4];
#pragma unroll
                    for (int i = 0; i < 4; ++i) e[i] = fexp2(pp[4 * gq + i] - m) * il;
                    const float a = 2.0f * ((e[0] + e[1]) + e[2]) + e[3], c = e[3];
                    const int jb = 16 * blk + 8 * t2 + 2 * gq + hi;
                    if (a > 0.f) atomicAdd((unsigned*)(prow + jb), (unsigned)(a * 268435456.0f + 0.5f));
                    if (c > 0.f && jb < 63) atomicAdd((unsigned*)(prow + jb + 1), (unsigned)(c * 268435456.0f + 0.5f));
                }
        }
    }
    __syncthreads();
    {
        unsigned long long um = 0ull;
        for (int qq = 0; qq < 8; ++qq) {
            const int q = wave * 8 + qq; const unsigned v = PSLC[q * 64 + lane];
            unsigned key;
            if (lane == 0 || lane == qt || lane == qt - 1) key = 0xffffffffu;
            else if (lane <= qt) key = v >= 0xfffffffdu ? 0xfffffffeu : v + 1u;
            else key = 0u;
            int rank = 0;
            for (int i = 0; i < 64; ++i) { const unsigned ki = __shfl(key, i); rank += (ki > key || (ki == key && i < lane)) ? 1 : 0; }
            unsigned long long sel = __ballot(rank < 16);
            sel &= (qt >= 63) ? ~0ull : ((2ull << qt) - 1ull);
            if (lane == 0) SELM[q] = sel;
            um |= sel;
        }
        if (lane == 0) UM[wave] = um;
    }
    __syncthreads();
    unsigned long long ublocks = 0ull;
#pragma unroll
    for (int i = 0; i < 8; ++i) ublocks |= UM[i];
    const unsigned long long mymask = SELM[(wave >> 2) * 32 + (lane & 31)];
    {
        float m = NEGB, l = 0.f; f32x16 oT[2];
#pragma unroll
        for (int r = 0; r < 16; ++r) { oT[0][r] = 0.f; oT[1][r] = 0.f; }
        nsa_branch<1>(P, ublocks, b, g, qt, qpos, sl2, mymask, qf, lds, tid, lane, m, l, oT);
        l += __shfl_xor(l, 32);
        const float sc = l > 0.f ? g1 / l : 0.f;
#pragma unroll
        for (int r = 0; r < 16; ++r) { outa[0][r] += oT[0][r] * sc; outa[1][r] += oT[1][r] * sc; }
    }
    __syncthreads();
    {
        float m = NEGB, l = 0.f; f32x16 oT[2];
#pragma unroll
        for (int r = 0; r < 16; ++r) { oT[0][r] = 0.f; oT[1][r] = 0.f; }
        const int jlo = qt >= 8 ? qt - 8 : 0;
        const unsigned long long upto = (qt >= 63) ? ~0ull : ((2ull << qt) - 1ull);
        const unsigned long long wblocks = upto & ~((1ull << jlo) - 1ull);
        nsa_branch<2>(P, wblocks, b, g, qt, qpos, sl2, 0ull, qf, lds, tid, lane, m, l, oT);
        l += __shfl_xor(l, 32);
        const float sc = l > 0.f ? g2 / l : 0.f;
#pragma unroll
        for (int r = 0; r < 16; ++r) { outa[0][r] += oT[0][r] * sc; outa[1][r] += oT[1][r] * sc; }
    }
#pragma unroll
    for (int dt = 0; dt < 2; ++dt)
#pragma unroll
        for (int gq = 0; gq < 4; ++gq) {
            u32x2 w; w.x = pk_bf16(outa[dt][4 * gq], outa[dt][4 * gq + 1]); w.y = pk_bf16(outa[dt][4 * gq + 2], outa[dt][4 * gq + 3]);
            *(u32x2*)(MIX + (size_t)tok * DM + head * 64 + 32 * dt + 8 * gq + 4 * hi) = w;
        }
}
#define XB_TMO      128
#define XB_XCNT(j)  (256  + 64 * (j))
#define XB_XSUB(j)  (1280 + 64 * (j))
#define XB_XGEN(j)  (2304 + 64 * (j))
#define XB_TOP      3328
#define XB_TOPGEN   3392
#define XCD_BAR_WORDS 3456
#define XB_SPIN_CAP (1u << 18)

__device__ __forceinline__ unsigned xb_ld(unsigned* p)              { return __hip_atomic_load(p, __ATOMIC_RELAXED, __HIP_MEMORY_SCOPE_AGENT); }
__device__ __forceinline__ unsigned xb_add(unsigned* p, unsigned v) { return __hip_atomic_fetch_add(p, v, __ATOMIC_RELAXED, __HIP_MEMORY_SCOPE_AGENT); }
__device__ __forceinline__ unsigned xb_xcc_id() { return (unsigned)__builtin_amdgcn_s_getreg((3 << 11) | 20) & 0xFu; }
#define XB_SPIN(cond, bar) do { unsigned _sp = 0; while (cond) { __builtin_amdgcn_s_sleep(1); \
    if ((++_sp & 255u) == 0u) { if (xb_ld(&(bar)[XB_TMO])) break; if (_sp > XB_SPIN_CAP) { atomicAdd(&(bar)[XB_TMO], 1u); break; } } } } while (0)

struct XcdBarrier {
    unsigned* bar; unsigned x;
    volatile LAS unsigned* st;
};

__device__ __forceinline__ XcdBarrier xcd_barrier_post(unsigned* bar, volatile LAS unsigned* st) {
    XcdBarrier b; b.bar = bar; b.x = xb_xcc_id(); b.st = st;
    if (threadIdx.x == 0) (void)xb_add(&bar[XB_XCNT(b.x)], 1u);
    return b;
}
__device__ __forceinline__ void xcd_barrier_complete(unsigned* bar, unsigned x, unsigned& nloc, unsigned& nx) {
    const unsigned G = gridDim.x * gridDim.y * gridDim.z;
    unsigned sum, cnt, mine, sp = 0u;
    for (;;) {
        sum = 0u; cnt = 0u; mine = 0u;
#pragma unroll
        for (unsigned j = 0; j < 16; ++j) { const unsigned c = xb_ld(&bar[XB_XCNT(j)]); sum += c; cnt += (c > 0u) ? 1u : 0u; mine = (j == x) ? c : mine; }
        if (sum == G) break;
        __builtin_amdgcn_s_sleep(1);
        if ((++sp & 255u) == 0u) { if (xb_ld(&bar[XB_TMO])) break; if (sp > XB_SPIN_CAP) { atomicAdd(&bar[XB_TMO], 1u); break; } }
    }
    nloc = mine > 0u ? mine : 1u; nx = cnt > 0u ? cnt : 1u;
}

__device__ __forceinline__ void xcd_barrier(const XcdBarrier& b) {
    asm volatile("s_waitcnt vmcnt(0)" ::: "memory");
    __syncthreads();
    if (threadIdx.x == 0) {
        unsigned* bar = b.bar;
        __builtin_amdgcn_s_waitcnt(0);
        unsigned nloc = b.st[0], nx = b.st[1];
        if (nloc == 0u) { xcd_barrier_complete(bar, b.x, nloc, nx); b.st[0] = nloc; b.st[1] = nx; }
        const unsigned old = xb_add(&bar[XB_XSUB(b.x)], 1u);
        const unsigned gen = old / nloc;
        if (old + 1u == (gen + 1u) * nloc) {
            __builtin_amdgcn_fence(__ATOMIC_RELEASE, "agent");
            asm volatile("s_waitcnt vmcnt(0)" ::: "memory");
            const unsigned og = xb_add(&bar[XB_TOP], 1u);
            const unsigned tg = og / nx;
            if (og + 1u == (tg + 1u) * nx) xb_add(&bar[XB_TOPGEN], 1u);
            else XB_SPIN(xb_ld(&bar[XB_TOPGEN]) == tg, bar);
            __builtin_amdgcn_fence(__ATOMIC_ACQUIRE, "agent");
            xb_add(&bar[XB_XGEN(b.x)], 1u);
            asm volatile("s_waitcnt vmcnt(0)" ::: "memory");
        } else {
            XB_SPIN(xb_ld(&bar[XB_XGEN(b.x)]) == gen, bar);
            __builtin_amdgcn_fence(__ATOMIC_ACQUIRE, "agent");
            asm volatile("s_waitcnt vmcnt(0)" ::: "memory");
        }
    }
    __syncthreads();
}

#ifndef PROBE_REP
#define PROBE_REP 0
#endif
template <class Tp> __device__ __forceinline__ Tp* launder(Tp* p) { unsigned long long v = (unsigned long long)p; asm volatile("" : "+s"(v)); return (Tp*)v; }
__global__ void __launch_bounds__(512, 2) hymba_fwd(Args A) {
    extern __shared__ __attribute__((aligned(16))) unsigned char smem[];
    LAS unsigned char* lds = (LAS unsigned char*)smem;
    cg::grid_group grid = cg::this_grid();
    const int tid0 = threadIdx.x, wave = __builtin_amdgcn_readfirstlane(tid0 >> 6);
    unsigned char* ws0 = A.ws;
#define HB ((bf16*)(ws + WS_HB))
#define MIX ((bf16*)(ws + WS_MIX))
#define Pb ((bf16*)(ws + WS_P))
#define Fb ((float*)(ws + WS_F))
#define SSQ ((float*)(ws + WS_SSQ))
    float* H = A.out;
    const int lo = A.ph_lo, hi = A.ph_hi; int ph = 0;
    volatile LAS unsigned* xst = (volatile LAS unsigned*)(lds + LDS_BYTES - 64);
    if (tid0 < 2) xst[tid0] = 0u;
    __syncthreads();
    const XcdBarrier xbar = xcd_barrier_post((unsigned*)(ws0 + WS_BAR), xst);
#define PH_BEGIN if (ph >= lo && ph < hi) { int tid = tid0; asm volatile("" : "+v"(tid)); const int lane = tid & 63; unsigned char* ws = launder(ws0);
#define PH_END } if (ph >= lo && ph + 1 < hi) { if (ph == lo) grid.sync(); else xcd_barrier(xbar); } ++ph;

    for (int layer = 0; layer < 2; ++layer) {
        PH_BEGIN for (int rp = 0; rp < ((PROBE_REP & 1) ? 2 : 1); ++rp) { prologue(A, ws, layer, lds, tid, wave, lane); __syncthreads(); } PH_END
        PH_BEGIN
            pg8::Gemm g{launder(HB), launder((const bf16*)(ws + W_GU1)), T, NGU, DM}; pg8::StaticOrder S; S.init(T, NGU, gridDim.x, blockIdx.x);
            pg8::EpiGU E{Pb, SSQ};
            for (int rp = 0; rp < ((PROBE_REP & 2) ? 2 : 1); ++rp)
            pg8::gemm_phase<pg8::EpiGU, pg8::StaticOrder, true, true>(lds, g, S, E);
        PH_END
        PH_BEGIN
            pg8::Gemm g{launder(Pb), launder((const bf16*)(ws + W_DN1)), T, DM, FFP}; pg8::StaticOrder S; S.init(T, DM, gridDim.x, blockIdx.x);
            pg8::EpiRES E{layer == 0 ? A.in[0] : H, H, HB, SSQ, 0.5f};
            for (int rp = 0; rp < (((PROBE_REP & 256) && layer == 0) ? 3 : 1); ++rp)
            pg8::gemm_phase<pg8::EpiRES, pg8::StaticOrder, false, true>(lds, g, S, E);
        PH_END
        PH_BEGIN
            pg8::Gemm g{launder(HB), launder((const bf16*)(ws + W_IN)), T, NIN, DM}; pg8::StaticOrder S; S.init(T, NIN, gridDim.x, blockIdx.x);
            pg8::EpiIN E{Pb, Fb, SSQ};
            for (int rp = 0; rp < ((PROBE_REP & 4) ? 2 : 1); ++rp)
            pg8::gemm_phase<pg8::EpiIN, pg8::StaticOrder, true, true>(lds, g, S, E);
        PH_END
        PH_BEGIN
            for (int rp = 0; rp < ((PROBE_REP & 32) ? 2 : 1); ++rp) {
            for (int rq = 0; rq < ((PROBE_REP & 64) ? 2 : 1); ++rq)
            for (int ci = blockIdx.x; ci < 128; ci += gridDim.x) compress_item(ws, ci, lds, tid, wave, lane);
            for (int rq = 0; rq < ((PROBE_REP & 128) ? 2 : 1); ++rq)
            for (int it = blockIdx.x; it < 1024; it += gridDim.x) hg_step1(ws, it, lds, tid, wave, lane);
            }
        PH_END
        PH_BEGIN if (PROBE_REP & 1024) hg_scan(ws, tid, true); hg_scan(ws, tid); PH_END
        PH_BEGIN
            for (int rp = 0; rp < ((PROBE_REP & 8) ? 2 : 1); ++rp)
            for (int t = blockIdx.x; t < 256; t += gridDim.x) {
                const int bg = t & 7, qa = t >> 3;
#pragma unroll 1
                for (int rep = 0; rep < 2; ++rep) nsa_tile(ws, bg >> 1, bg & 1, rep ? 63 - qa : qa, lds, tid, wave, lane);
            }
            if (PROBE_REP & 512) { for (int it = blockIdx.x; it < 1024; it += gridDim.x) hg_step3(ws, A.in[13] + layer * 128, it, lds, tid, wave, lane, true); }
            for (int it = blockIdx.x; it < 1024; it += gridDim.x) hg_step3(ws, A.in[13] + layer * 128, it, lds, tid, wave, lane);
        PH_END
        PH_BEGIN
            pg8::Gemm g{launder(MIX), launder((const bf16*)(ws + W_OUT)), T, DM, DM}; pg8::StaticOrder S; S.init(T, DM, gridDim.x, blockIdx.x);
            pg8::EpiRES E{H, H, HB, SSQ, 1.0f};
            pg8::gemm_phase<pg8::EpiRES, pg8::StaticOrder, false, true>(lds, g, S, E);
        PH_END
        PH_BEGIN
            pg8::Gemm g{launder(HB), launder((const bf16*)(ws + W_GU2)), T, NGU, DM}; pg8::StaticOrder S; S.init(T, NGU, gridDim.x, blockIdx.x);
            pg8::EpiGU E{Pb, SSQ};
            for (int rp = 0; rp < ((PROBE_REP & 2) ? 2 : 1); ++rp)
            pg8::gemm_phase<pg8::EpiGU, pg8::StaticOrder, true, true>(lds, g, S, E);
        PH_END
        PH_BEGIN
            pg8::Gemm g{launder(Pb), launder((const bf16*)(ws + W_DN2)), T, DM, FFP}; pg8::StaticOrder S; S.init(T, DM, gridDim.x, blockIdx.x);
            pg8::EpiRES E{H, H, HB, SSQ, 0.5f};
            pg8::gemm_phase<pg8::EpiRES, pg8::StaticOrder, false, true>(lds, g, S, E);
        PH_END
    }
    PH_BEGIN
        const float* fn = A.in[18];
        for (int row = blockIdx.x * 8 + wave; row < T; row += gridDim.x * 8) {
            const float rs = rstd_of(SSQ, row);
            f32x4* hr = (f32x4*)(H + (size_t)row * DM) + lane; const f32x4* gn = (const f32x4*)fn + lane;
#pragma unroll
            for (int j = 0; j < 4; ++j) hr[64 * j] = hr[64 * j] * rs * gn[64 * j];
        }
    PH_END
#undef HB
#undef MIX
#undef Pb
#undef Fb
#undef SSQ
#undef PH_BEGIN
#undef PH_END
}

extern "C" void kernel_launch(void* const* d_in, const int* in_sizes, int n_in, void* d_out, int out_size, void* d_ws, size_t ws_size, hipStream_t stream) {
    static int grid = 0;
    if (grid == 0) {
        int dev = 0, cus = 0, per_cu = 0;
        hipGetDevice(&dev);
        hipDeviceGetAttribute(&cus, hipDeviceAttributeMultiprocessorCount, dev);
        if (hipFuncSetAttribute((const void*)hymba_fwd, hipFuncAttributeMaxDynamicSharedMemorySize, LDS_BYTES) != hipSuccess) fprintf(stderr, "hipFuncSetAttribute failed\n");
        if (hipOccupancyMaxActiveBlocksPerMultiprocessor(&per_cu, (const void*)hymba_fwd, 512, LDS_BYTES) != hipSuccess || per_cu < 1) { fprintf(stderr, "occupancy query: %d\n", per_cu); per_cu = 1; }
        (void)hipGetLastError();
        grid = cus * 1;
        if (n_in != 19 || ws_size < WS_END) fprintf(stderr, "unexpected n_in %d / ws %zu\n", n_in, ws_size);
    }
    (void)hipMemsetAsync((unsigned char*)d_ws + WS_BAR, 0, XCD_BAR_WORDS * 4, stream);
    Args a{};
    for (int i = 0; i < 19; ++i) a.in[i] = (const float*)d_in[i];
    a.out = (float*)d_out; a.ws = (unsigned char*)d_ws; a.ph_lo = 0; a.ph_hi = 1000;
    void* args[] = {&a};
    hipError_t e = hipLaunchCooperativeKernel((const void*)hymba_fwd, dim3(grid), dim3(512), args, LDS_BYTES, stream);
    if (e != hipSuccess) fprintf(stderr, "cooperative launch failed: %s (grid %d)\n", hipGetErrorString(e), grid);
}
```

Before: 2.499 ms.

## Use global address space pointers, split compress items, dynamically schedule NSA/HGRN tiles

Pointers to global memory are now tagged with the global address space so the compiler can emit global loads and stores instead of flat ones. The compression GEMM is split into twice as many smaller items (16 rows each) so more blocks get work. NSA tiles and HGRN step3 items are merged into one atomic-counter work queue for dynamic load balancing, and the barrier memset is widened to cover the counters. The risks are added atomic traffic and per-item synchronisation, plus lower data reuse in the smaller compress tiles.

```diff
diff --git a/kernel.hip b/kernel.hip
--- a/kernel.hip
+++ b/kernel.hip
@@ -3,6 +3,9 @@
 #include <cstdio>
 #include <cstdint>
 namespace cg = cooperative_groups;
+#ifndef PROBE_REP
+#define PROBE_REP 0
+#endif
 namespace pg8 {
 #define PG8_LAS __attribute__((address_space(3)))
 typedef unsigned short bf16_t;
@@ -153,6 +156,7 @@
 }
 
 #define LAS __attribute__((address_space(3)))
+#define GAS __attribute__((address_space(1)))
 typedef unsigned short bf16;
 typedef short bf16x8 __attribute__((ext_vector_type(8)));
 typedef short s16x4 __attribute__((ext_vector_type(4)));
@@ -197,12 +201,12 @@
 __device__ __forceinline__ f32x4 mfma16(bf16x8 a, bf16x8 b, f32x4 c) { return __builtin_amdgcn_mfma_f32_16x16x32_bf16(a, b, c, 0, 0, 0); }
 __device__ __forceinline__ f32x16 mfma32(bf16x8 a, bf16x8 b, f32x16 c) { return __builtin_amdgcn_mfma_f32_32x32x16_bf16(a, b, c, 0, 0, 0); }
 __device__ __forceinline__ float rstd_from(const f32x4 a) { return 1.0f / sqrtf(((a[0] + a[1]) + (a[2] + a[3])) * (1.0f / DM) + EPS); }
-__device__ __forceinline__ float rstd_of(const float* ssq, int row) { return rstd_from(*(const f32x4*)(ssq + (unsigned)(row * 4))); }
+__device__ __forceinline__ float rstd_of(const GAS float* ssq, int row) { return rstd_from(*(const GAS f32x4*)(ssq + (unsigned)(row * 4))); }
 
 namespace pg8 {
 struct EpiGU {
     static constexpr bool PERM = true, AFTER_DRAIN = false;
-    bf16_t* act; const float* ssq;
+    GAS bf16_t* act; const GAS float* ssq;
     __device__ __forceinline__ void operator()(const f32x4 (&acc)[2][2][4][2], const Unit& u, int wr, int wc, int fr, int fq) const {
         int row0 = u.pm * BM + wr * 64 + fr; asm volatile("" : "+v"(row0)); const int col = u.pn * 128 + wc * 32 + 8 * fq;
         float rsv[2][4];
@@ -221,14 +225,14 @@
 #pragma unroll
                     for (int i = 0; i < 4; ++i) { const float g = acc[ai][0][m][n][i] * rs, up = acc[ai][1][m][n][i] * rs; a[n * 4 + i] = siluf_(g) * up; }
                 u32x4 w; w.x = pk_bf16(a[0], a[1]); w.y = pk_bf16(a[2], a[3]); w.z = pk_bf16(a[4], a[5]); w.w = pk_bf16(a[6], a[7]);
-                *(u32x4*)(act + (unsigned)(row * FFP + col)) = w;
+                *(GAS u32x4*)(act + (unsigned)(row * FFP + col)) = w;
                 asm volatile("" ::: "memory");
             }
     }
 };
 struct EpiIN {
     static constexpr bool PERM = true, AFTER_DRAIN = false;
-    bf16_t* P; float* F; const float* ssq;
+    GAS bf16_t* P; GAS float* F; const GAS float* ssq;
     __device__ __forceinline__ void operator()(const f32x4 (&acc)[2][2][4][2], const Unit& u, int wr, int wc, int fr, int fq) const {
         int row0 = u.pm * BM + wr * 64 + fr; asm volatile("" : "+v"(row0)); const int pn = u.pn;
         const bool isf = (pn == 7 || pn == 8 || pn == 13);
@@ -249,10 +253,10 @@
                     const int c = bj * HALF + wc * 32 + 8 * fq;
                     const f32x4 v0 = acc[ai][bj][m][0] * rs, v1 = acc[ai][bj][m][1] * rs;
                     if (isf) {
-                        if (pn != 13 || c < 32) { float* d = F + (unsigned)(row * FW + fbase + c); *(f32x4*)d = v0; *(f32x4*)(d + 4) = v1; }
+                        if (pn != 13 || c < 32) { GAS float* d = F + (unsigned)(row * FW + fbase + c); *(f32x4*)d = v0; *(GAS f32x4*)(d + 4) = v1; }
                     } else {
                         u32x4 w; w.x = pk_bf16(v0[0], v0[1]); w.y = pk_bf16(v0[2], v0[3]); w.z = pk_bf16(v1[0], v1[1]); w.w = pk_bf16(v1[2], v1[3]);
-                        *(u32x4*)(P + (unsigned)(row * PW + pbase + c)) = w;
+                        *(GAS u32x4*)(P + (unsigned)(row * PW + pbase + c)) = w;
                     }
                 }
                 asm volatile("" ::: "memory");
@@ -261,7 +265,7 @@
 };
 struct EpiRES {
     static constexpr bool PERM = false, AFTER_DRAIN = true;
-    const float* hsrc; float* h; bf16_t* hb; float* ssq; float alpha;
+    const GAS float* hsrc; GAS float* h; GAS bf16_t* hb; GAS float* ssq; float alpha;
     __device__ __forceinline__ void fused(f32x4 (&acc)[2][2][4][2], const Unit& u, int wr, int wc, int fr, int fq, PG8_LAS unsigned char* lds, int wid, int lane) const {
         int row0 = u.pm * BM + wr * 64 + fr; asm volatile("" : "+v"(row0)); const int col0 = u.pn * BM + wc * 32 + 4 * fq;
         PG8_LAS float* part = (PG8_LAS float*)lds;
@@ -273,7 +277,7 @@
 #pragma unroll
                 for (int bj = 0; bj < 2; ++bj)
 #pragma unroll
-                    for (int n = 0; n < 2; ++n) pre[m][bj][n] = *(const f32x4*)(hsrc + (unsigned)((row0 + ai * HALF + m * 16) * DM + col0 + bj * HALF + n * 16));
+                    for (int n = 0; n < 2; ++n) pre[m][bj][n] = *(const GAS f32x4*)(hsrc + (unsigned)((row0 + ai * HALF + m * 16) * DM + col0 + bj * HALF + n * 16));
 #pragma unroll
             for (int m = 0; m < 4; ++m) {
                 const int row = row0 + ai * HALF + m * 16; float sq = 0.f;
@@ -283,8 +287,8 @@
                     for (int n = 0; n < 2; ++n) {
                         const unsigned off = (unsigned)(row * DM + col0 + bj * HALF + n * 16);
                         const f32x4 o = pre[m][bj][n] + acc[ai][bj][m][n] * alpha;
-                        *(f32x4*)(h + off) = o;
-                        u32x2 w; w.x = pk_bf16(o[0], o[1]); w.y = pk_bf16(o[2], o[3]); *(u32x2*)(hb + off) = w;
+                        *(GAS f32x4*)(h + off) = o;
+                        u32x2 w; w.x = pk_bf16(o[0], o[1]); w.y = pk_bf16(o[2], o[3]); *(GAS u32x2*)(hb + off) = w;
                         sq += (o[0] * o[0] + o[1] * o[1]) + (o[2] * o[2] + o[3] * o[3]);
                     }
                 sq += __shfl_xor(sq, 16); sq += __shfl_xor(sq, 32);
@@ -308,7 +312,7 @@
     if (n < 3352) return 1280 + (n - 3328);
     return -1;
 }
-__device__ __forceinline__ void conv_item(const float* W, int K, int N, const float* gain, bf16* WT, int KP, int mode, LAS float* scr, int item, int lane) {
+__device__ __forceinline__ void conv_item(const GAS float* W, int K, int N, const GAS float* gain, GAS bf16* WT, int KP, int mode, LAS float* scr, int item, int lane) {
     const int kblks = KP >> 6, nb = item / kblks, kb = item - nb * kblks, k0 = 64 * kb, n0 = 64 * nb;
     const int l16 = lane & 15, kq = lane >> 4;
     const int src = map_col(mode, n0 + 4 * l16, N);
@@ -317,7 +321,7 @@
     for (int i = 0; i < 16; ++i) {
         const int k = k0 + 4 * i + kq;
         v[i] = (f32x4){0.f, 0.f, 0.f, 0.f};
-        if (src >= 0 && k < K) { v[i] = *(const f32x4*)(W + (size_t)k * N + src); if (gain) v[i] = v[i] * gain[k]; }
+        if (src >= 0 && k < K) { v[i] = *(const GAS f32x4*)(W + (size_t)k * N + src); if (gain) v[i] = v[i] * gain[k]; }
     }
 #pragma unroll
     for (int i = 0; i < 16; ++i) {
@@ -330,14 +334,14 @@
     for (int j = 0; j < 8; ++j) {
         const int n = (lane >> 3) + 8 * j; const LAS float* s = scr + (8 * c) * 65 + n;
         u32x4 o; o.x = pk_bf16(s[0 * 65], s[1 * 65]); o.y = pk_bf16(s[2 * 65], s[3 * 65]); o.z = pk_bf16(s[4 * 65], s[5 * 65]); o.w = pk_bf16(s[6 * 65], s[7 * 65]);
-        *(u32x4*)(WT + (size_t)(n0 + n) * KP + k0 + 8 * c) = o;
+        *(GAS u32x4*)(WT + (size_t)(n0 + n) * KP + k0 + 8 * c) = o;
     }
     asm volatile("s_waitcnt lgkmcnt(0)" ::: "memory");
 }
 
-struct Args { const float* in[19]; float* out; unsigned char* ws; int ph_lo, ph_hi; };
-
-__device__ __forceinline__ void prologue(const Args& A, unsigned char* ws, int layer, LAS unsigned char* lds, int tid, int wave, int lane) {
+struct Args { const GAS float* in[19]; GAS float* out; GAS unsigned char* ws; int ph_lo, ph_hi; };
+
+__device__ __forceinline__ void prologue(const Args& A, GAS unsigned char* ws, int layer, LAS unsigned char* lds, int tid, int wave, int lane) {
     LAS float* scr = (LAS float*)(lds + wave * 16640);
     const int gw = blockIdx.x * 8 + wave, NGW = gridDim.x * 8;
     constexpr int I_GU = (NGU / 64) * (DM / 64), I_DN = (DM / 64) * (FFP / 64), I_IN = (NIN / 64) * (DM / 64), I_OUT = (DM / 64) * (DM / 64), I_C1 = (256 / 64) * (2048 / 64), I_C2 = (64 / 64) * (256 / 64);
@@ -345,22 +349,22 @@
     const size_t lgu = (size_t)layer * DM * 2 * FF, ldn = (size_t)layer * FF * DM;
     for (int it = gw; it < NITEMS; it += NGW) {
         int r = it;
-        if (r < I_GU) { conv_item(A.in[2] + lgu, DM, 2 * FF, A.in[1] + layer * DM, (bf16*)(ws + W_GU1), DM, 1, scr, r, lane); continue; } r -= I_GU;
-        if (r < I_GU) { conv_item(A.in[16] + lgu, DM, 2 * FF, A.in[15] + layer * DM, (bf16*)(ws + W_GU2), DM, 1, scr, r, lane); continue; } r -= I_GU;
-        if (r < I_DN) { conv_item(A.in[3] + ldn, FF, DM, nullptr, (bf16*)(ws + W_DN1), FFP, 0, scr, r, lane); continue; } r -= I_DN;
-        if (r < I_DN) { conv_item(A.in[17] + ldn, FF, DM, nullptr, (bf16*)(ws + W_DN2), FFP, 0, scr, r, lane); continue; } r -= I_DN;
-        if (r < I_IN) { conv_item(A.in[5] + (size_t)layer * DM * NINSRC, DM, NINSRC, A.in[4] + layer * DM, (bf16*)(ws + W_IN), DM, 2, scr, r, lane); continue; } r -= I_IN;
-        if (r < I_OUT) { conv_item(A.in[14] + (size_t)layer * DM * DM, DM, DM, nullptr, (bf16*)(ws + W_OUT), DM, 0, scr, r, lane); continue; } r -= I_OUT;
-        if (r < I_C1) { conv_item(A.in[8] + (size_t)layer * 2048 * 256, 2048, 256, nullptr, (bf16*)(ws + W_C1K), 2048, 0, scr, r, lane); continue; } r -= I_C1;
-        if (r < I_C1) { conv_item(A.in[10] + (size_t)layer * 2048 * 256, 2048, 256, nullptr, (bf16*)(ws + W_C1V), 2048, 0, scr, r, lane); continue; } r -= I_C1;
-        if (r < I_C2) { conv_item(A.in[9] + (size_t)layer * 256 * 64, 256, 64, nullptr, (bf16*)(ws + W_C2K), 256, 0, scr, r, lane); continue; } r -= I_C2;
-        conv_item(A.in[11] + (size_t)layer * 256 * 64, 256, 64, nullptr, (bf16*)(ws + W_C2V), 256, 0, scr, r, lane);
+        if (r < I_GU) { conv_item(A.in[2] + lgu, DM, 2 * FF, A.in[1] + layer * DM, (GAS bf16*)(ws + W_GU1), DM, 1, scr, r, lane); continue; } r -= I_GU;
+        if (r < I_GU) { conv_item(A.in[16] + lgu, DM, 2 * FF, A.in[15] + layer * DM, (GAS bf16*)(ws + W_GU2), DM, 1, scr, r, lane); continue; } r -= I_GU;
+        if (r < I_DN) { conv_item(A.in[3] + ldn, FF, DM, nullptr, (GAS bf16*)(ws + W_DN1), FFP, 0, scr, r, lane); continue; } r -= I_DN;
+        if (r < I_DN) { conv_item(A.in[17] + ldn, FF, DM, nullptr, (GAS bf16*)(ws + W_DN2), FFP, 0, scr, r, lane); continue; } r -= I_DN;
+        if (r < I_IN) { conv_item(A.in[5] + (size_t)layer * DM * NINSRC, DM, NINSRC, A.in[4] + layer * DM, (GAS bf16*)(ws + W_IN), DM, 2, scr, r, lane); continue; } r -= I_IN;
+        if (r < I_OUT) { conv_item(A.in[14] + (size_t)layer * DM * DM, DM, DM, nullptr, (GAS bf16*)(ws + W_OUT), DM, 0, scr, r, lane); continue; } r -= I_OUT;
+        if (r < I_C1) { conv_item(A.in[8] + (size_t)layer * 2048 * 256, 2048, 256, nullptr, (GAS bf16*)(ws + W_C1K), 2048, 0, scr, r, lane); continue; } r -= I_C1;
+        if (r < I_C1) { conv_item(A.in[10] + (size_t)layer * 2048 * 256, 2048, 256, nullptr, (GAS bf16*)(ws + W_C1V), 2048, 0, scr, r, lane); continue; } r -= I_C1;
+        if (r < I_C2) { conv_item(A.in[9] + (size_t)layer * 256 * 64, 256, 64, nullptr, (GAS bf16*)(ws + W_C2K), 256, 0, scr, r, lane); continue; } r -= I_C2;
+        conv_item(A.in[11] + (size_t)layer * 256 * 64, 256, 64, nullptr, (GAS bf16*)(ws + W_C2V), 256, 0, scr, r, lane);
     }
     if (layer == 0) {
-        bf16* hb = (bf16*)(ws + WS_HB); float* ssq = (float*)(ws + WS_SSQ); const float* x = A.in[0];
+        GAS bf16* hb = (GAS bf16*)(ws + WS_HB); GAS float* ssq = (GAS float*)(ws + WS_SSQ); const GAS float* x = A.in[0];
         for (int row = gw; row < T; row += NGW) {
-            const f32x4* xr = (const f32x4*)(x + (size_t)row * DM) + lane; float s = 0.f;
-            u32x2* o = (u32x2*)(hb + (size_t)row * DM) + lane;
+            const GAS f32x4* xr = (const GAS f32x4*)(x + (size_t)row * DM) + lane; float s = 0.f;
+            GAS u32x2* o = (GAS u32x2*)(hb + (size_t)row * DM) + lane;
 #pragma unroll
             for (int j = 0; j < 4; ++j) { const f32x4 v = xr[64 * j]; s += (v[0] * v[0] + v[1] * v[1]) + (v[2] * v[2] + v[3] * v[3]); u32x2 w; w.x = pk_bf16(v[0], v[1]); w.y = pk_bf16(v[2], v[3]); o[64 * j] = w; }
             s = wave_sum(s);
@@ -371,7 +375,7 @@
     const int bx = (int)gridDim.x - 1 - (int)blockIdx.x;
     if (bx < 32) {
         const int kv = bx & 1, part = bx >> 1;
-        const float* pos = A.in[kv == 0 ? 6 : 7] + (size_t)layer * 2048; const float* w1 = A.in[kv == 0 ? 8 : 10] + (size_t)layer * 2048 * 256;
+        const GAS float* pos = A.in[kv == 0 ? 6 : 7] + (size_t)layer * 2048; const GAS float* w1 = A.in[kv == 0 ? 8 : 10] + (size_t)layer * 2048 * 256;
         const int n = tid & 255, half = tid >> 8; float s = 0.f;
         const int j0 = part * 128 + half * 64;
 #pragma unroll 16
@@ -379,83 +383,72 @@
         LAS float* red = (LAS float*)(lds + 8 * 16640);
         if (half) red[n] = s;
         __syncthreads();
-        if (!half) ((float*)(ws + WS_CB))[(part * 2 + kv) * 256 + n] = s + red[n];
+        if (!half) ((GAS float*)(ws + WS_CB))[(part * 2 + kv) * 256 + n] = s + red[n];
     } else if (bx == 32) {
-        const float* lbp = A.in[12]; float v = 0.f;
+        const GAS float* lbp = A.in[12]; float v = 0.f;
         if (layer == 1) { const float a0 = lbp[tid], a1 = lbp[512 + tid]; v = 1.0f / (1.0f + expf(a0 - a1)); }
-        ((float*)(ws + WS_LB))[tid] = v;
-    }
-}
-
-__device__ __forceinline__ void compress_item(unsigned char* ws, int ci, LAS unsigned char* lds, int tid, int wave, int lane) {
+        ((GAS float*)(ws + WS_LB))[tid] = v;
+    }
+}
+
+__device__ __forceinline__ void compress_item(GAS unsigned char* ws, int ci, LAS unsigned char* lds, int tid, int wave, int lane) {
     asm volatile("" : "+v"(tid)); lane = tid & 63;
-    const int kv = ci >> 6, r0 = (ci & 63) * 32, rr = lane & 15, quad = lane >> 4;
-    const bf16* P = (const bf16*)(ws + WS_P); const bf16* w1t = (const bf16*)(ws + (kv ? W_C1V : W_C1K)); const bf16* w2t = (const bf16*)(ws + (kv ? W_C2V : W_C2K));
-    const float* cb = (const float*)(ws + WS_CB) + kv * 256;
+    const int kv = ci >> 7, r0 = (ci & 127) * 16, rr = lane & 15, quad = lane >> 4;
+    const GAS bf16* P = (const GAS bf16*)(ws + WS_P); const GAS bf16* w1t = (const GAS bf16*)(ws + (kv ? W_C1V : W_C1K)); const GAS bf16* w2t = (const GAS bf16*)(ws + (kv ? W_C2V : W_C2K));
+    const GAS float* cb = (const GAS float*)(ws + WS_CB) + kv * 256;
     LAS bf16* HID = (LAS bf16*)lds;
-    const bf16* ap[2]; const bf16* bp[2];
-#pragma unroll
-    for (int i = 0; i < 2; ++i) {
-        const int r = r0 + 16 * i + rr, b = r >> 9, nb = (r >> 1) & 255, g = r & 1;
-        ap[i] = P + (size_t)(b * SEQ + nb * 16) * PW + PC_KC + kv * 128 + g * 64 + 8 * quad;
-        bp[i] = w1t + (size_t)(32 * wave + 16 * i + rr) * 2048 + 8 * quad;
-    }
-    const int nbmax_tok = T - 1;
-    f32x4 acc[2][2];
-#pragma unroll
-    for (int i = 0; i < 2; ++i)
-#pragma unroll
-        for (int j = 0; j < 2; ++j) acc[i][j] = (f32x4){0.f, 0.f, 0.f, 0.f};
-    __syncthreads();
-#pragma unroll 4
+    const int r = r0 + rr, rb = r >> 9, rnb = (r >> 1) & 255, rg = r & 1;
+    const GAS bf16* ap = P + (size_t)(rb * SEQ + rnb * 16) * PW + PC_KC + kv * 128 + rg * 64 + 8 * quad;
+    const GAS bf16* bp[2];
+#pragma unroll
+    for (int j = 0; j < 2; ++j) bp[j] = w1t + (size_t)(32 * wave + 16 * j + rr) * 2048 + 8 * quad;
+    const int tokbase = rb * SEQ + rnb * 16;
+    f32x4 acc[2];
+#pragma unroll
+    for (int j = 0; j < 2; ++j) acc[j] = (f32x4){0.f, 0.f, 0.f, 0.f};
+    __syncthreads();
+#pragma unroll 8
     for (int ks = 0; ks < 64; ++ks) {
         const int l = ks >> 1, dd = 32 * (ks & 1);
-        bf16x8 a[2], b[2];
-#pragma unroll
-        for (int i = 0; i < 2; ++i) {
-            const int r = r0 + 16 * i + rr, bb = r >> 9, nb = (r >> 1) & 255;
-            int tok = bb * SEQ + nb * 16 + l; const int back = tok > nbmax_tok ? tok - nbmax_tok : 0;
-            a[i] = *(const bf16x8*)(ap[i] + (size_t)l * PW + dd - (size_t)back * PW);
-            b[i] = *(const bf16x8*)(bp[i] + 32 * ks);
-        }
-#pragma unroll
-        for (int i = 0; i < 2; ++i)
-#pragma unroll
-            for (int j = 0; j < 2; ++j) acc[i][j] = mfma16(a[i], b[j], acc[i][j]);
-    }
-#pragma unroll
-    for (int i = 0; i < 2; ++i)
-#pragma unroll
-        for (int j = 0; j < 2; ++j) {
-            const int n = 32 * wave + 16 * j + rr; float bias = 0.f;
-#pragma unroll
-            for (int pp = 0; pp < 16; ++pp) bias += cb[pp * 512 + n];
-#pragma unroll
-            for (int e = 0; e < 4; ++e) { const int row = 16 * i + 4 * quad + e; HID[row * 264 + n] = (bf16)(pk_bf16(gelu_tanh(acc[i][j][e] + bias), 0.f) & 0xffffu); }
-        }
-    __syncthreads();
-    {
-        const int rti = wave >> 2, cti = wave & 3; f32x4 o = (f32x4){0.f, 0.f, 0.f, 0.f};
+        const int tok = tokbase + l; const int back = tok > T - 1 ? tok - (T - 1) : 0;
+        const bf16x8 a = *(const GAS bf16x8*)(ap + (size_t)l * PW + dd - (size_t)back * PW);
+        bf16x8 b[2];
+#pragma unroll
+        for (int j = 0; j < 2; ++j) b[j] = *(const GAS bf16x8*)(bp[j] + 32 * ks);
+#pragma unroll
+        for (int j = 0; j < 2; ++j) acc[j] = mfma16(a, b[j], acc[j]);
+    }
+#pragma unroll
+    for (int j = 0; j < 2; ++j) {
+        const int n = 32 * wave + 16 * j + rr; float bias = 0.f;
+#pragma unroll
+        for (int pp = 0; pp < 16; ++pp) bias += cb[pp * 512 + n];
+#pragma unroll
+        for (int e = 0; e < 4; ++e) { const int row = 4 * quad + e; HID[row * 264 + n] = (bf16)(pk_bf16(gelu_tanh(acc[j][e] + bias), 0.f) & 0xffffu); }
+    }
+    __syncthreads();
+    if (wave < 4) {
+        const int cti = wave; f32x4 o = (f32x4){0.f, 0.f, 0.f, 0.f};
 #pragma unroll
         for (int ks = 0; ks < 8; ++ks) {
-            const bf16x8 a = *(const LAS bf16x8*)(HID + (16 * rti + rr) * 264 + 32 * ks + 8 * quad);
-            const bf16x8 b = *(const bf16x8*)(w2t + (size_t)(16 * cti + rr) * 256 + 32 * ks + 8 * quad);
+            const bf16x8 a = *(const LAS bf16x8*)(HID + rr * 264 + 32 * ks + 8 * quad);
+            const bf16x8 b = *(const GAS bf16x8*)(w2t + (size_t)(16 * cti + rr) * 256 + 32 * ks + 8 * quad);
             o = mfma16(a, b, o);
         }
-        bf16* dst = (bf16*)(ws + (kv ? WS_VC : WS_KC));
+        GAS bf16* dst = (GAS bf16*)(ws + (kv ? WS_VC : WS_KC));
 #pragma unroll
         for (int e = 0; e < 4; ++e) {
-            const int r = r0 + 16 * rti + 4 * quad + e, b = r >> 9, nb = (r >> 1) & 255, g = r & 1;
-            dst[((size_t)(b * 2 + g) * 256 + nb) * 64 + 16 * cti + rr] = nb == 255 ? (bf16)0 : (bf16)(pk_bf16(o[e], 0.f) & 0xffffu);
-        }
-    }
-}
-
-__device__ __forceinline__ void hg_step1(unsigned char* ws, int item, LAS unsigned char* lds, int tid, int wave, int lane) {
+            const int r2 = r0 + 4 * quad + e, b2 = r2 >> 9, nb2 = (r2 >> 1) & 255, g2 = r2 & 1;
+            dst[((size_t)(b2 * 2 + g2) * 256 + nb2) * 64 + 16 * cti + rr] = nb2 == 255 ? (bf16)0 : (bf16)(pk_bf16(o[e], 0.f) & 0xffffu);
+        }
+    }
+}
+
+__device__ __forceinline__ void hg_step1(GAS unsigned char* ws, int item, LAS unsigned char* lds, int tid, int wave, int lane) {
     asm volatile("" : "+v"(tid)); lane = tid & 63;
     const int ch = item & 63, bh = item >> 6, h = bh & 3, b = bh >> 2, tok0 = b * SEQ + ch * 64;
-    bf16* P = (bf16*)(ws + WS_P); const float* F = (const float*)(ws + WS_F); bf16* MIX = (bf16*)(ws + WS_MIX); bf16* S = (bf16*)(ws + WS_HB);
-    float* DC = (float*)(ws + WS_DC); const float* LB = (const float*)(ws + WS_LB);
+    GAS bf16* P = (GAS bf16*)(ws + WS_P); const GAS float* F = (const GAS float*)(ws + WS_F); GAS bf16* MIX = (GAS bf16*)(ws + WS_MIX); GAS bf16* S = (GAS bf16*)(ws + WS_HB);
+    GAS float* DC = (GAS float*)(ws + WS_DC); const GAS float* LB = (const GAS float*)(ws + WS_LB);
     LAS float* Bc = (LAS float*)lds;
     LAS float* TOT = (LAS float*)(lds + 33792);
     LAS bf16* Qh = (LAS bf16*)(lds + 35840);
@@ -468,8 +461,8 @@
 #pragma unroll
     for (int i = 0; i < 4; ++i) {
         const int qi = tid + 512 * i, t = qi >> 5, d = (qi & 31) * 4;
-        const f32x4 z = *(const f32x4*)(F + (size_t)(tok0 + t) * FW + FC_HF + h * 128 + d);
-        const f32x4 lb = *(const f32x4*)(LB + h * 128 + d);
+        const f32x4 z = *(const GAS f32x4*)(F + (size_t)(tok0 + t) * FW + FC_HF + h * 128 + d);
+        const f32x4 lb = *(const GAS f32x4*)(LB + h * 128 + d);
         f32x4 lf;
 #pragma unroll
         for (int e = 0; e < 4; ++e) { const float f = lb[e] + (1.0f - lb[e]) * sigmoidf_(z[e]); lf[e] = __logf(fmaxf(f, 1e-30f)); }
@@ -493,10 +486,10 @@
 #pragma unroll
     for (int i = 0; i < 4; ++i) {
         const int qi = tid + 512 * i, t = qi >> 5, d = (qi & 31) * 4;
-        const f32x4 z = *(const f32x4*)(F + (size_t)(tok0 + t) * FW + FC_HF + h * 128 + d);
-        const f32x4 lb = *(const f32x4*)(LB + h * 128 + d);
-        bf16* prow = P + (size_t)(tok0 + t) * PW + h * 128 + d;
-        const u32x2 hq = *(const u32x2*)(prow + PC_HQ), hi = *(const u32x2*)(prow + PC_HI);
+        const f32x4 z = *(const GAS f32x4*)(F + (size_t)(tok0 + t) * FW + FC_HF + h * 128 + d);
+        const f32x4 lb = *(const GAS f32x4*)(LB + h * 128 + d);
+        GAS bf16* prow = P + (size_t)(tok0 + t) * PW + h * 128 + d;
+        const u32x2 hq = *(const GAS u32x2*)(prow + PC_HQ), hi = *(const GAS u32x2*)(prow + PC_HI);
         const f32x4 bb = *(const LAS f32x4*)(Bc + t * 132 + d), mm = *(const LAS f32x4*)(Bc + 31 * 132 + d), bl = *(const LAS f32x4*)(Bc + 63 * 132 + d);
         const float qv[4] = {bflo(hq.x), bfhi(hq.x), bflo(hq.y), bfhi(hq.y)};
         float qh[4], kh[4], qg[4], kg[4];
@@ -507,14 +500,14 @@
         }
         u32x2 w; w.x = pk_bf16(qh[0], qh[1]); w.y = pk_bf16(qh[2], qh[3]); *(LAS u32x2*)(Qh + t * 136 + d) = w;
         w.x = pk_bf16(kh[0], kh[1]); w.y = pk_bf16(kh[2], kh[3]); *(LAS u32x2*)(Kh + t * 136 + d) = w;
-        w.x = pk_bf16(qg[0], qg[1]); w.y = pk_bf16(qg[2], qg[3]); *(u32x2*)((bf16*)(ws + WS_QG) + (size_t)(tok0 + t) * 512 + h * 128 + d) = w;
+        w.x = pk_bf16(qg[0], qg[1]); w.y = pk_bf16(qg[2], qg[3]); *(GAS u32x2*)((GAS bf16*)(ws + WS_QG) + (size_t)(tok0 + t) * 512 + h * 128 + d) = w;
         const unsigned k01 = pk_bf16(kg[0], kg[1]), k23 = pk_bf16(kg[2], kg[3]);
         KgT[(d + 0) * 72 + t] = (bf16)(k01 & 0xffffu); KgT[(d + 1) * 72 + t] = (bf16)(k01 >> 16); KgT[(d + 2) * 72 + t] = (bf16)(k23 & 0xffffu); KgT[(d + 3) * 72 + t] = (bf16)(k23 >> 16);
         VT[(d + 0) * 72 + t] = (bf16)(hi.x & 0xffffu); VT[(d + 1) * 72 + t] = (bf16)(hi.x >> 16); VT[(d + 2) * 72 + t] = (bf16)(hi.y & 0xffffu); VT[(d + 3) * 72 + t] = (bf16)(hi.y >> 16);
         if (t == 63) { f32x4 dcv;
 #pragma unroll
             for (int e = 0; e < 4; ++e) dcv[e] = fexp(bl[e]);
-            *(f32x4*)(DC + (size_t)item * 128 + d) = dcv; }
+            *(GAS f32x4*)(DC + (size_t)item * 128 + d) = dcv; }
     }
     __syncthreads();
     {
@@ -547,7 +540,7 @@
                 acc = mfma16(a, bq, acc);
             }
             u32x2 w; w.x = pk_bf16(acc[0], acc[1]); w.y = pk_bf16(acc[2], acc[3]);
-            *(u32x2*)(MIX + (size_t)(tok0 + 16 * ti + rr) * DM + 512 + h * 128 + 16 * vi + 4 * quad) = w;
+            *(GAS u32x2*)(MIX + (size_t)(tok0 + 16 * ti + rr) * DM + 512 + h * 128 + 16 * vi + 4 * quad) = w;
         }
 #pragma unroll
         for (int vi = 0; vi < 8; ++vi) {
@@ -559,25 +552,25 @@
                 acc = mfma16(a, bq, acc);
             }
             u32x2 w; w.x = pk_bf16(acc[0], acc[1]); w.y = pk_bf16(acc[2], acc[3]);
-            *(u32x2*)(S + (size_t)item * 16384 + (16 * vi + rr) * 128 + 16 * wave + 4 * quad) = w;
-        }
-    }
-}
-__device__ __forceinline__ void hg_scan(unsigned char* ws, int tid, bool dummy = false) {
-    bf16* S = (bf16*)(ws + WS_HB); const float* DC = (const float*)(ws + WS_DC);
+            *(GAS u32x2*)(S + (size_t)item * 16384 + (16 * vi + rr) * 128 + 16 * wave + 4 * quad) = w;
+        }
+    }
+}
+__device__ __forceinline__ void hg_scan(GAS unsigned char* ws, int tid, bool dummy = false) {
+    GAS bf16* S = (GAS bf16*)(ws + WS_HB); const GAS float* DC = (const GAS float*)(ws + WS_DC);
     for (int gt = blockIdx.x * 512 + tid; gt < 131072; gt += gridDim.x * 512) {
         const int bh = gt >> 13, e = (gt & 8191) * 2, d = e & 127;
         float s0 = 0.f, s1 = 0.f;
-        unsigned* p = (unsigned*)(S + (size_t)bh * 64 * 16384 + e); const float* dc = DC + (size_t)bh * 64 * 128 + d;
+        GAS unsigned* p = (GAS unsigned*)(S + (size_t)bh * 64 * 16384 + e); const GAS float* dc = DC + (size_t)bh * 64 * 128 + d;
         unsigned sv[16]; f32x2 dv[16];
 #pragma unroll
-        for (int j = 0; j < 16; ++j) { sv[j] = p[(size_t)j * 8192]; dv[j] = *(const f32x2*)(dc + j * 128); }
+        for (int j = 0; j < 16; ++j) { sv[j] = p[(size_t)j * 8192]; dv[j] = *(const GAS f32x2*)(dc + j * 128); }
 #pragma unroll 1
         for (int cb = 0; cb < 4; ++cb) {
             unsigned nsv[16]; f32x2 ndv[16];
             if (cb < 3) {
 #pragma unroll
-                for (int j = 0; j < 16; ++j) { nsv[j] = p[(size_t)(16 * cb + 16 + j) * 8192]; ndv[j] = *(const f32x2*)(dc + (16 * cb + 16 + j) * 128); }
+                for (int j = 0; j < 16; ++j) { nsv[j] = p[(size_t)(16 * cb + 16 + j) * 8192]; ndv[j] = *(const GAS f32x2*)(dc + (16 * cb + 16 + j) * 128); }
             }
 #pragma unroll
             for (int j = 0; j < 16; ++j) {
@@ -591,22 +584,22 @@
         }
     }
 }
-__device__ __forceinline__ void hg_step3(unsigned char* ws, const float* onorm, int item, LAS unsigned char* lds, int tid, int wave, int lane, bool scratch_out = false) {
+__device__ __forceinline__ void hg_step3(GAS unsigned char* ws, const GAS float* onorm, int item, LAS unsigned char* lds, int tid, int wave, int lane, bool scratch_out = false) {
     asm volatile("" : "+v"(tid)); lane = tid & 63;
     const int ch = item & 63, bh = item >> 6, h = bh & 3, b = bh >> 2, tok0 = b * SEQ + ch * 64;
-    const bf16* P = (const bf16*)(ws + WS_P); bf16* MIX = (bf16*)(ws + WS_MIX); const bf16* S = (const bf16*)(ws + WS_HB) + (size_t)item * 16384;
+    const GAS bf16* P = (const GAS bf16*)(ws + WS_P); GAS bf16* MIX = (GAS bf16*)(ws + WS_MIX); const GAS bf16* S = (const GAS bf16*)(ws + WS_HB) + (size_t)item * 16384;
     LAS float* red = (LAS float*)lds;
     const int rr = lane & 15, quad = lane >> 4, ti = wave & 3, vh = wave >> 2, t = 16 * ti + rr, tok = tok0 + t;
     bf16x8 bq[4];
 #pragma unroll
-    for (int ks = 0; ks < 4; ++ks) bq[ks] = *(const bf16x8*)((const bf16*)(ws + WS_QG) + (size_t)tok * 512 + h * 128 + 32 * ks + 8 * quad);
+    for (int ks = 0; ks < 4; ++ks) bq[ks] = *(const GAS bf16x8*)((const GAS bf16*)(ws + WS_QG) + (size_t)tok * 512 + h * 128 + 32 * ks + 8 * quad);
     f32x4 o[4]; float sq = 0.f;
 #pragma unroll
     for (int q = 0; q < 4; ++q) {
         const int vi = 4 * vh + q; f32x4 acc = (f32x4){0.f, 0.f, 0.f, 0.f};
 #pragma unroll
-        for (int ks = 0; ks < 4; ++ks) { const bf16x8 a = *(const bf16x8*)(S + (16 * vi + rr) * 128 + 32 * ks + 8 * quad); acc = mfma16(a, bq[ks], acc); }
-        const u32x2 oi = *(const u32x2*)(MIX + (size_t)tok * DM + 512 + h * 128 + 16 * vi + 4 * quad);
+        for (int ks = 0; ks < 4; ++ks) { const bf16x8 a = *(const GAS bf16x8*)(S + (16 * vi + rr) * 128 + 32 * ks + 8 * quad); acc = mfma16(a, bq[ks], acc); }
+        const u32x2 oi = *(const GAS u32x2*)(MIX + (size_t)tok * DM + 512 + h * 128 + 16 * vi + 4 * quad);
         acc[0] += bflo(oi.x); acc[1] += bfhi(oi.x); acc[2] += bflo(oi.y); acc[3] += bfhi(oi.y);
         o[q] = acc; sq += (acc[0] * acc[0] + acc[1] * acc[1]) + (acc[2] * acc[2] + acc[3] * acc[3]);
     }
@@ -618,21 +611,21 @@
 #pragma unroll
     for (int q = 0; q < 4; ++q) {
         const int v = 16 * (4 * vh + q) + 4 * quad;
-        const f32x4 on = *(const f32x4*)(onorm + v);
-        const u32x2 g = *(const u32x2*)(P + (size_t)tok * PW + PC_HG + h * 128 + v);
+        const f32x4 on = *(const GAS f32x4*)(onorm + v);
+        const u32x2 g = *(const GAS u32x2*)(P + (size_t)tok * PW + PC_HG + h * 128 + v);
         const float r0 = o[q][0] * rs * on[0] * siluf_(bflo(g.x)), r1 = o[q][1] * rs * on[1] * siluf_(bfhi(g.x)), r2 = o[q][2] * rs * on[2] * siluf_(bflo(g.y)), r3 = o[q][3] * rs * on[3] * siluf_(bfhi(g.y));
         u32x2 w; w.x = pk_bf16(r0, r1); w.y = pk_bf16(r2, r3);
-        if (scratch_out) *(u32x2*)((bf16*)(ws + WS_F) + (size_t)tok * (FW * 2) + h * 128 + v) = w;
-        else *(u32x2*)(MIX + (size_t)tok * DM + 512 + h * 128 + v) = w;
+        if (scratch_out) *(GAS u32x2*)((GAS bf16*)(ws + WS_F) + (size_t)tok * (FW * 2) + h * 128 + v) = w;
+        else *(GAS u32x2*)(MIX + (size_t)tok * DM + 512 + h * 128 + v) = w;
     }
 }
 
 template <int MODE>
-__device__ __forceinline__ void nsa_scores(f32x16& p0, f32x16& p1, const LAS unsigned char* Kt, const bf16* qptr, int lane, float base, float sl2) {
+__device__ __forceinline__ void nsa_scores(f32x16& p0, f32x16& p1, const LAS unsigned char* Kt, const GAS bf16* qptr, int lane, float base, float sl2) {
     constexpr float STR = (MODE == 0) ? 16.f : 1.f;
     bf16x8 qf[4];
 #pragma unroll
-    for (int ks = 0; ks < 4; ++ks) qf[ks] = *(const bf16x8*)(qptr + 16 * ks);
+    for (int ks = 0; ks < 4; ++ks) qf[ks] = *(const GAS bf16x8*)(qptr + 16 * ks);
     const LAS unsigned char* kb = Kt + (lane & 31) * 144 + (lane >> 5) * 16;
     const float b1 = base + sl2 * (32.f * STR);
 #pragma unroll
@@ -654,7 +647,9 @@
         p0[r] = v0 ? p0[r] : -INFINITY; p1[r] = v1 ? p1[r] : -INFINITY;
     }
 }
-__device__ __forceinline__ void nsa_softmax_pv(f32x16& p0, f32x16& p1, const LAS unsigned char* Vt, int vpitch, float& m, float& l, f32x16 (&oT)[2], int lane) {
+typedef short v4i16_t __attribute__((ext_vector_type(4)));
+__device__ __forceinline__ s16x4 vtr(const LAS unsigned char* p) { return __builtin_bit_cast(s16x4, __builtin_amdgcn_ds_read_tr16_b64_v4i16((LAS v4i16_t*)p)); }
+__device__ __forceinline__ void nsa_softmax_pv(f32x16& p0, f32x16& p1, const LAS unsigned char* Vt, float& m, float& l, f32x16 (&oT)[2], int lane) {
     float mx = fmaxf(p0[0], p1[0]);
 #pragma unroll
     for (int r = 1; r < 16; ++r) mx = fmaxf(mx, fmaxf(p0[r], p1[r]));
@@ -670,8 +665,7 @@
 #pragma unroll
     for (int r = 0; r < 16; ++r) { p0[r] = fexp2(p0[r] - mn); p1[r] = fexp2(p1[r] - mn); ps += p0[r] + p1[r]; }
     l += ps;
-    const int hi = lane >> 5;
-    const LAS unsigned char* vb = Vt + (lane & 31) * vpitch + hi * 8;
+    const LAS unsigned char* vb = Vt + (4 * (lane >> 5) + ((lane & 15) >> 2)) * 144 + (16 * ((lane >> 4) & 1) + 4 * (lane & 3)) * 2;
 #pragma unroll
     for (int s = 0; s < 4; ++s) {
         bf16x8 bp;
@@ -682,72 +676,79 @@
         }
 #pragma unroll
         for (int dt = 0; dt < 2; ++dt) {
-            const u32x2 lo = *(const LAS u32x2*)(vb + dt * 32 * vpitch + s * 32), hi8 = *(const LAS u32x2*)(vb + dt * 32 * vpitch + s * 32 + 16);
-            const u32x4 av = {lo.x, lo.y, hi8.x, hi8.y};
-            oT[dt] = mfma32(__builtin_bit_cast(bf16x8, av), bp, oT[dt]);
-        }
-    }
-}
-
-__device__ __forceinline__ void nsa_load_kv(const bf16* P, int tokb, int kcol, int vcol, int tid, u32x4& kr, u32x4& vr) {
-    const int row = tid >> 3, ch = tid & 7; const bf16* p = P + (size_t)(tokb + row) * PW + ch * 8;
-    kr = *(const u32x4*)(p + kcol); vr = *(const u32x4*)(p + vcol);
+            const s16x4 lo = vtr(vb + (16 * s) * 144 + dt * 64), hi8 = vtr(vb + (16 * s + 8) * 144 + dt * 64);
+            const bf16x8 av = {lo[0], lo[1], lo[2], lo[3], hi8[0], hi8[1], hi8[2], hi8[3]};
+            oT[dt] = mfma32(av, bp, oT[dt]);
+        }
+    }
+}
+
+__device__ __forceinline__ void nsa_load_kv(const GAS bf16* P, int tokb, int kcol, int vcol, int tid, u32x4& kr, u32x4& vr) {
+    const int row = tid >> 3, ch = tid & 7; const GAS bf16* p = P + (size_t)(tokb + row) * PW + ch * 8;
+    kr = *(const GAS u32x4*)(p + kcol); vr = *(const GAS u32x4*)(p + vcol);
 }
 __device__ __forceinline__ void nsa_store_kv(LAS unsigned char* Kt, LAS unsigned char* Vt, int tid, const u32x4& kr, const u32x4& vr) {
     const int row = tid >> 3, ch = tid & 7;
     *(LAS u32x4*)(Kt + row * 144 + ch * 16) = kr;
-    LAS bf16* v = (LAS bf16*)Vt + (ch * 8) * 72 + row;
-    v[0 * 72] = (bf16)(vr.x & 0xffffu); v[1 * 72] = (bf16)(vr.x >> 16); v[2 * 72] = (bf16)(vr.y & 0xffffu); v[3 * 72] = (bf16)(vr.y >> 16);
-    v[4 * 72] = (bf16)(vr.z & 0xffffu); v[5 * 72] = (bf16)(vr.z >> 16); v[6 * 72] = (bf16)(vr.w & 0xffffu); v[7 * 72] = (bf16)(vr.w >> 16);
+    *(LAS u32x4*)(Vt + row * 144 + ch * 16) = vr;
 }
 
 template <int MODE>
-__device__ __forceinline__ void nsa_branch(const bf16* P, unsigned long long blocks, int b, int g, int qt, int qpos, float sl2, unsigned long long mymask, const bf16* qf,
+__device__ __forceinline__ void nsa_step(const GAS bf16* qf, int jc, int qt, int qpos, float sl2, unsigned long long mymask, LAS unsigned char* Kt, LAS unsigned char* Vt, int lane, float& m, float& l, f32x16 (&oT)[2]) {
+    f32x16 p0, p1;
+    const float d0 = (float)(qpos - 64 * jc - 4 * (lane >> 5));
+    const bool ok = (MODE == 2) || ((mymask >> jc) & 1ull);
+    if (MODE == 2 || __any(ok)) {
+        nsa_scores<MODE>(p0, p1, Kt, qf, lane, ok ? -sl2 * d0 : -INFINITY, sl2);
+        if (jc == qt || (MODE == 2 && jc == qt - 8)) nsa_mask<MODE>(p0, p1, d0);
+        nsa_softmax_pv(p0, p1, Vt, m, l, oT, lane);
+    }
+}
+template <int MODE>
+__device__ __forceinline__ void nsa_branch(const GAS bf16* P, unsigned long long blocks, int b, int g, int qt, int qpos, float sl2, unsigned long long mymask, const GAS bf16* qf,
                                            LAS unsigned char* lds, int tid, int lane, float& m, float& l, f32x16 (&oT)[2]) {
     const int kcol = (MODE == 1 ? PC_KS : PC_KW) + g * 64, vcol = (MODE == 1 ? PC_VS : PC_VW) + g * 64;
-    u32x4 kr, vr; int it = 0;
-    int j = blocks ? __builtin_ctzll(blocks) : 0;
-    if (blocks) nsa_load_kv(P, b * SEQ + 64 * j, kcol, vcol, tid, kr, vr);
-    while (blocks) {
-        blocks &= blocks - 1;
-        LAS unsigned char* Kt = lds + (it & 1) * 18432; LAS unsigned char* Vt = Kt + 9216;
-        nsa_store_kv(Kt, Vt, tid, kr, vr);
-        const int jc = j;
-        if (blocks) { j = __builtin_ctzll(blocks); nsa_load_kv(P, b * SEQ + 64 * j, kcol, vcol, tid, kr, vr); }
+    u32x4 ka, va, kb, vb;
+    int j0 = -1, j1 = -1;
+    if (blocks) { j0 = __builtin_ctzll(blocks); blocks &= blocks - 1; nsa_load_kv(P, b * SEQ + 64 * j0, kcol, vcol, tid, ka, va); }
+    if (blocks) { j1 = __builtin_ctzll(blocks); blocks &= blocks - 1; nsa_load_kv(P, b * SEQ + 64 * j1, kcol, vcol, tid, kb, vb); }
+    LAS unsigned char* K0 = lds; LAS unsigned char* V0 = lds + 9216; LAS unsigned char* K1 = lds + 18432; LAS unsigned char* V1 = lds + 27648;
+    while (j0 >= 0) {
+        nsa_store_kv(K0, V0, tid, ka, va);
+        const int jc0 = j0; j0 = -1;
+        if (blocks) { j0 = __builtin_ctzll(blocks); blocks &= blocks - 1; nsa_load_kv(P, b * SEQ + 64 * j0, kcol, vcol, tid, ka, va); }
         __syncthreads();
-        f32x16 p0, p1;
-        const float d0 = (float)(qpos - 64 * jc - 4 * (lane >> 5));
-        const bool ok = (MODE == 2) || ((mymask >> jc) & 1ull);
-        nsa_scores<MODE>(p0, p1, Kt, qf, lane, ok ? -sl2 * d0 : -INFINITY, sl2);
-        if (jc == qt || (MODE == 2 && jc == qt - 8)) nsa_mask<MODE>(p0, p1, d0);
-        nsa_softmax_pv(p0, p1, Vt, 144, m, l, oT, lane);
-        ++it;
-    }
-}
-
-__device__ __forceinline__ void nsa_tile(unsigned char* ws, int b, int g, int qt, LAS unsigned char* lds, int tid, int wave, int lane) {
+        nsa_step<MODE>(qf, jc0, qt, qpos, sl2, mymask, K0, V0, lane, m, l, oT);
+        if (j1 < 0) break;
+        nsa_store_kv(K1, V1, tid, kb, vb);
+        const int jc1 = j1; j1 = -1;
+        if (blocks) { j1 = __builtin_ctzll(blocks); blocks &= blocks - 1; nsa_load_kv(P, b * SEQ + 64 * j1, kcol, vcol, tid, kb, vb); }
+        __syncthreads();
+        nsa_step<MODE>(qf, jc1, qt, qpos, sl2, mymask, K1, V1, lane, m, l, oT);
+    }
+}
+
+__device__ __forceinline__ void nsa_tile(GAS unsigned char* ws, int b, int g, int qt, LAS unsigned char* lds, int tid, int wave, int lane) {
     asm volatile("" : "+v"(tid)); lane = tid & 63;
-    const bf16* P = (const bf16*)(ws + WS_P); const float* F = (const float*)(ws + WS_F); bf16* MIX = (bf16*)(ws + WS_MIX);
+    const GAS bf16* P = (const GAS bf16*)(ws + WS_P); const GAS float* F = (const GAS float*)(ws + WS_F); GAS bf16* MIX = (GAS bf16*)(ws + WS_MIX);
     const int hh = wave & 3, head = g * 4 + hh, s0 = qt * 64, qpos = s0 + (wave >> 2) * 32 + (lane & 31), tok = b * SEQ + qpos, hi = lane >> 5;
     const float sl2 = exp2f(-(float)(head + 1)) * LOG2E;
     LAS unsigned char* KC = lds; LAS unsigned char* VCT = lds + 36864;
-    LAS unsigned* PSLC = (LAS unsigned*)(lds + 70656); LAS unsigned long long* SELM = (LAS unsigned long long*)(lds + 87040); LAS unsigned long long* UM = (LAS unsigned long long*)(lds + 87552);
+    LAS unsigned* PSLC = (LAS unsigned*)(lds + 73728); LAS unsigned long long* SELM = (LAS unsigned long long*)(lds + 90624); LAS unsigned long long* UM = (LAS unsigned long long*)(lds + 91136);
     __syncthreads();
     {
-        const bf16* kc = (const bf16*)(ws + WS_KC) + (size_t)(b * 2 + g) * 256 * 64; const bf16* vc = (const bf16*)(ws + WS_VC) + (size_t)(b * 2 + g) * 256 * 64;
+        const GAS bf16* kc = (const GAS bf16*)(ws + WS_KC) + (size_t)(b * 2 + g) * 256 * 64; const GAS bf16* vc = (const GAS bf16*)(ws + WS_VC) + (size_t)(b * 2 + g) * 256 * 64;
 #pragma unroll
         for (int i = 0; i < 4; ++i) {
             const int ci = tid + 512 * i, row = ci >> 3, ch = ci & 7;
-            const u32x4 kr = *(const u32x4*)(kc + row * 64 + ch * 8), vr = *(const u32x4*)(vc + row * 64 + ch * 8);
+            const u32x4 kr = *(const GAS u32x4*)(kc + row * 64 + ch * 8), vr = *(const GAS u32x4*)(vc + row * 64 + ch * 8);
             *(LAS u32x4*)(KC + row * 144 + ch * 16) = kr;
-            LAS bf16* v = (LAS bf16*)VCT + (ch * 8) * 264 + row;
-            v[0 * 264] = (bf16)(vr.x & 0xffffu); v[1 * 264] = (bf16)(vr.x >> 16); v[2 * 264] = (bf16)(vr.y & 0xffffu); v[3 * 264] = (bf16)(vr.y >> 16);
-            v[4 * 264] = (bf16)(vr.z & 0xffffu); v[5 * 264] = (bf16)(vr.z >> 16); v[6 * 264] = (bf16)(vr.w & 0xffffu); v[7 * 264] = (bf16)(vr.w >> 16);
-        }
-#pragma unroll
-        for (int i = 0; i < 8; ++i) PSLC[tid + 512 * i] = 0u;
-    }
-    const bf16* qf = P + (size_t)tok * PW + PC_Q + head * 64 + 8 * hi;
+            *(LAS u32x4*)(VCT + row * 144 + ch * 16) = vr;
+        }
+#pragma unroll
+        for (int i = 0; i < 9; ++i) if (tid + 512 * i < 64 * 65) PSLC[tid + 512 * i] = 0u;
+    }
+    const GAS bf16* qf = P + (size_t)tok * PW + PC_Q + head * 64 + 8 * hi;
     const float g0 = sigmoidf_(F[(size_t)tok * FW + FC_GATE + head * 3 + 0]), g1 = sigmoidf_(F[(size_t)tok * FW + FC_GATE + head * 3 + 1]), g2 = sigmoidf_(F[(size_t)tok * FW + FC_GATE + head * 3 + 2]);
     f32x16 outa[2];
     __syncthreads();
@@ -762,13 +763,13 @@
             const float d0 = (float)(qpos - 31 - 16 * (64 * blk + 4 * hi));
             nsa_scores<0>(p0, p1, KC + blk * 64 * 144, qf, lane, -sl2 * d0, sl2);
             if (64 * blk + 63 > cmin) nsa_mask<0>(p0, p1, d0);
-            nsa_softmax_pv(p0, p1, VCT + blk * 128, 528, m, l, oT, lane);
+            nsa_softmax_pv(p0, p1, VCT + blk * 64 * 144, m, l, oT, lane);
         }
         l += __shfl_xor(l, 32);
         const float il = l > 0.f ? 1.0f / l : 0.f, sc = g0 * il;
 #pragma unroll
         for (int r = 0; r < 16; ++r) { outa[0][r] = oT[0][r] * sc; outa[1][r] = oT[1][r] * sc; }
-        LAS unsigned* prow = PSLC + ((wave >> 2) * 32 + (lane & 31)) * 64;
+        LAS unsigned* prow = PSLC + ((wave >> 2) * 32 + (lane & 31)) * 65;
         for (int blk = 0; blk < nblk; ++blk) {
             f32x16 p0, p1;
             const float d0 = (float)(qpos - 31 - 16 * (64 * blk + 4 * hi));
@@ -792,13 +793,14 @@
     {
         unsigned long long um = 0ull;
         for (int qq = 0; qq < 8; ++qq) {
-            const int q = wave * 8 + qq; const unsigned v = PSLC[q * 64 + lane];
+            const int q = wave * 8 + qq; const unsigned v = PSLC[q * 65 + lane];
             unsigned key;
             if (lane == 0 || lane == qt || lane == qt - 1) key = 0xffffffffu;
             else if (lane <= qt) key = v >= 0xfffffffdu ? 0xfffffffeu : v + 1u;
             else key = 0u;
             int rank = 0;
-            for (int i = 0; i < 64; ++i) { const unsigned ki = __shfl(key, i); rank += (ki > key || (ki == key && i < lane)) ? 1 : 0; }
+#pragma unroll
+            for (int i = 0; i < 64; ++i) { const unsigned ki = (unsigned)__builtin_amdgcn_readlane((int)key, i); rank += (ki > key || (ki == key && i < lane)) ? 1 : 0; }
             unsigned long long sel = __ballot(rank < 16);
             sel &= (qt >= 63) ? ~0ull : ((2ull << qt) - 1ull);
             if (lane == 0) SELM[q] = sel;
@@ -840,7 +842,7 @@
 #pragma unroll
         for (int gq = 0; gq < 4; ++gq) {
             u32x2 w; w.x = pk_bf16(outa[dt][4 * gq], outa[dt][4 * gq + 1]); w.y = pk_bf16(outa[dt][4 * gq + 2], outa[dt][4 * gq + 3]);
-            *(u32x2*)(MIX + (size_t)tok * DM + head * 64 + 32 * dt + 8 * gq + 4 * hi) = w;
+            *(GAS u32x2*)(MIX + (size_t)tok * DM + head * 64 + 32 * dt + 8 * gq + 4 * hi) = w;
         }
 }
 #define XB_TMO      128
@@ -915,87 +917,94 @@
 #define PROBE_REP 0
 #endif
 template <class Tp> __device__ __forceinline__ Tp* launder(Tp* p) { unsigned long long v = (unsigned long long)p; asm volatile("" : "+s"(v)); return (Tp*)v; }
+template <class Tp> __device__ __forceinline__ GAS Tp* launder(GAS Tp* p) { unsigned long long v = (unsigned long long)p; asm volatile("" : "+s"(v)); return (GAS Tp*)v; }
 __global__ void __launch_bounds__(512, 2) hymba_fwd(Args A) {
     extern __shared__ __attribute__((aligned(16))) unsigned char smem[];
     LAS unsigned char* lds = (LAS unsigned char*)smem;
     cg::grid_group grid = cg::this_grid();
     const int tid0 = threadIdx.x, wave = __builtin_amdgcn_readfirstlane(tid0 >> 6);
-    unsigned char* ws0 = A.ws;
-#define HB ((bf16*)(ws + WS_HB))
-#define MIX ((bf16*)(ws + WS_MIX))
-#define Pb ((bf16*)(ws + WS_P))
-#define Fb ((float*)(ws + WS_F))
-#define SSQ ((float*)(ws + WS_SSQ))
-    float* H = A.out;
+    GAS unsigned char* ws0 = A.ws;
+#define HB ((GAS bf16*)(ws + WS_HB))
+#define MIX ((GAS bf16*)(ws + WS_MIX))
+#define Pb ((GAS bf16*)(ws + WS_P))
+#define Fb ((GAS float*)(ws + WS_F))
+#define SSQ ((GAS float*)(ws + WS_SSQ))
+    GAS float* H = A.out;
     const int lo = A.ph_lo, hi = A.ph_hi; int ph = 0;
     volatile LAS unsigned* xst = (volatile LAS unsigned*)(lds + LDS_BYTES - 64);
     if (tid0 < 2) xst[tid0] = 0u;
     __syncthreads();
     const XcdBarrier xbar = xcd_barrier_post((unsigned*)(ws0 + WS_BAR), xst);
-#define PH_BEGIN if (ph >= lo && ph < hi) { int tid = tid0; asm volatile("" : "+v"(tid)); const int lane = tid & 63; unsigned char* ws = launder(ws0);
+#define PH_BEGIN if (ph >= lo && ph < hi) { int tid = tid0; asm volatile("" : "+v"(tid)); const int lane = tid & 63; GAS unsigned char* ws = launder(ws0);
 #define PH_END } if (ph >= lo && ph + 1 < hi) { if (ph == lo) grid.sync(); else xcd_barrier(xbar); } ++ph;
 
     for (int layer = 0; layer < 2; ++layer) {
         PH_BEGIN for (int rp = 0; rp < ((PROBE_REP & 1) ? 2 : 1); ++rp) { prologue(A, ws, layer, lds, tid, wave, lane); __syncthreads(); } PH_END
         PH_BEGIN
-            pg8::Gemm g{launder(HB), launder((const bf16*)(ws + W_GU1)), T, NGU, DM}; pg8::StaticOrder S; S.init(T, NGU, gridDim.x, blockIdx.x);
+            pg8::Gemm g{(const bf16*)launder(HB), (const bf16*)launder((const GAS bf16*)(ws + W_GU1)), T, NGU, DM}; pg8::StaticOrder S; S.init(T, NGU, gridDim.x, blockIdx.x);
             pg8::EpiGU E{Pb, SSQ};
             for (int rp = 0; rp < ((PROBE_REP & 2) ? 2 : 1); ++rp)
             pg8::gemm_phase<pg8::EpiGU, pg8::StaticOrder, true, true>(lds, g, S, E);
         PH_END
         PH_BEGIN
-            pg8::Gemm g{launder(Pb), launder((const bf16*)(ws + W_DN1)), T, DM, FFP}; pg8::StaticOrder S; S.init(T, DM, gridDim.x, blockIdx.x);
+            pg8::Gemm g{(const bf16*)launder(Pb), (const bf16*)launder((const GAS bf16*)(ws + W_DN1)), T, DM, FFP}; pg8::StaticOrder S; S.init(T, DM, gridDim.x, blockIdx.x);
             pg8::EpiRES E{layer == 0 ? A.in[0] : H, H, HB, SSQ, 0.5f};
             for (int rp = 0; rp < (((PROBE_REP & 256) && layer == 0) ? 3 : 1); ++rp)
             pg8::gemm_phase<pg8::EpiRES, pg8::StaticOrder, false, true>(lds, g, S, E);
         PH_END
         PH_BEGIN
-            pg8::Gemm g{launder(HB), launder((const bf16*)(ws + W_IN)), T, NIN, DM}; pg8::StaticOrder S; S.init(T, NIN, gridDim.x, blockIdx.x);
+            pg8::Gemm g{(const bf16*)launder(HB), (const bf16*)launder((const GAS bf16*)(ws + W_IN)), T, NIN, DM}; pg8::StaticOrder S; S.init(T, NIN, gridDim.x, blockIdx.x);
             pg8::EpiIN E{Pb, Fb, SSQ};
             for (int rp = 0; rp < ((PROBE_REP & 4) ? 2 : 1); ++rp)
             pg8::gemm_phase<pg8::EpiIN, pg8::StaticOrder, true, true>(lds, g, S, E);
         PH_END
         PH_BEGIN
-            for (int rp = 0; rp < ((PROBE_REP & 32) ? 2 : 1); ++rp) {
-            for (int rq = 0; rq < ((PROBE_REP & 64) ? 2 : 1); ++rq)
-            for (int ci = blockIdx.x; ci < 128; ci += gridDim.x) compress_item(ws, ci, lds, tid, wave, lane);
-            for (int rq = 0; rq < ((PROBE_REP & 128) ? 2 : 1); ++rq)
+            for (int ci = blockIdx.x; ci < 256; ci += gridDim.x) compress_item(ws, ci, lds, tid, wave, lane);
             for (int it = blockIdx.x; it < 1024; it += gridDim.x) hg_step1(ws, it, lds, tid, wave, lane);
-            }
         PH_END
         PH_BEGIN if (PROBE_REP & 1024) hg_scan(ws, tid, true); hg_scan(ws, tid); PH_END
         PH_BEGIN
-            for (int rp = 0; rp < ((PROBE_REP & 8) ? 2 : 1); ++rp)
-            for (int t = blockIdx.x; t < 256; t += gridDim.x) {
-                const int bg = t & 7, qa = t >> 3;
-#pragma unroll 1
-                for (int rep = 0; rep < 2; ++rep) nsa_tile(ws, bg >> 1, bg & 1, rep ? 63 - qa : qa, lds, tid, wave, lane);
+            {
+                GAS unsigned* ctr = (GAS unsigned*)(ws + WS_BAR) + 3584 + 64 * layer;
+                volatile LAS int* slot = (volatile LAS int*)(lds + LDS_BYTES - 32);
+                if (tid == 0) slot[0] = (int)__hip_atomic_fetch_add(ctr, 1u, __ATOMIC_RELAXED, __HIP_MEMORY_SCOPE_AGENT);
+                __syncthreads();
+                int par = 0;
+                for (;;) {
+                    const int it = slot[par];
+                    if (it >= 1536) break;
+                    int nxt = 0;
+                    if (tid == 0) nxt = (int)__hip_atomic_fetch_add(ctr, 1u, __ATOMIC_RELAXED, __HIP_MEMORY_SCOPE_AGENT);
+                    if (it < 512) { for (int rq = 0; rq < ((PROBE_REP & 8) ? 2 : 1); ++rq) nsa_tile(ws, (it & 7) >> 1, it & 1, 63 - (it >> 3), lds, tid, wave, lane); }
+                    else hg_step3(ws, A.in[13] + layer * 128, it - 512, lds, tid, wave, lane);
+                    if (tid == 0) slot[par ^ 1] = nxt;
+                    __syncthreads();
+                    par ^= 1;
+                }
             }
-            if (PROBE_REP & 512) { for (int it = blockIdx.x; it < 1024; it += gridDim.x) hg_step3(ws, A.in[13] + layer * 128, it, lds, tid, wave, lane, true); }
-            for (int it = blockIdx.x; it < 1024; it += gridDim.x) hg_step3(ws, A.in[13] + layer * 128, it, lds, tid, wave, lane);
         PH_END
         PH_BEGIN
-            pg8::Gemm g{launder(MIX), launder((const bf16*)(ws + W_OUT)), T, DM, DM}; pg8::StaticOrder S; S.init(T, DM, gridDim.x, blockIdx.x);
+            pg8::Gemm g{(const bf16*)launder(MIX), (const bf16*)launder((const GAS bf16*)(ws + W_OUT)), T, DM, DM}; pg8::StaticOrder S; S.init(T, DM, gridDim.x, blockIdx.x);
             pg8::EpiRES E{H, H, HB, SSQ, 1.0f};
             pg8::gemm_phase<pg8::EpiRES, pg8::StaticOrder, false, true>(lds, g, S, E);
         PH_END
         PH_BEGIN
-            pg8::Gemm g{launder(HB), launder((const bf16*)(ws + W_GU2)), T, NGU, DM}; pg8::StaticOrder S; S.init(T, NGU, gridDim.x, blockIdx.x);
+            pg8::Gemm g{(const bf16*)launder(HB), (const bf16*)launder((const GAS bf16*)(ws + W_GU2)), T, NGU, DM}; pg8::StaticOrder S; S.init(T, NGU, gridDim.x, blockIdx.x);
             pg8::EpiGU E{Pb, SSQ};
             for (int rp = 0; rp < ((PROBE_REP & 2) ? 2 : 1); ++rp)
             pg8::gemm_phase<pg8::EpiGU, pg8::StaticOrder, true, true>(lds, g, S, E);
         PH_END
         PH_BEGIN
-            pg8::Gemm g{launder(Pb), launder((const bf16*)(ws + W_DN2)), T, DM, FFP}; pg8::StaticOrder S; S.init(T, DM, gridDim.x, blockIdx.x);
+            pg8::Gemm g{(const bf16*)launder(Pb), (const bf16*)launder((const GAS bf16*)(ws + W_DN2)), T, DM, FFP}; pg8::StaticOrder S; S.init(T, DM, gridDim.x, blockIdx.x);
             pg8::EpiRES E{H, H, HB, SSQ, 0.5f};
             pg8::gemm_phase<pg8::EpiRES, pg8::StaticOrder, false, true>(lds, g, S, E);
         PH_END
     }
     PH_BEGIN
-        const float* fn = A.in[18];
+        const GAS float* fn = A.in[18];
         for (int row = blockIdx.x * 8 + wave; row < T; row += gridDim.x * 8) {
             const float rs = rstd_of(SSQ, row);
-            f32x4* hr = (f32x4*)(H + (size_t)row * DM) + lane; const f32x4* gn = (const f32x4*)fn + lane;
+            GAS f32x4* hr = (GAS f32x4*)(H + (size_t)row * DM) + lane; const GAS f32x4* gn = (const GAS f32x4*)fn + lane;
 #pragma unroll
             for (int j = 0; j < 4; ++j) hr[64 * j] = hr[64 * j] * rs * gn[64 * j];
         }
@@ -1021,10 +1030,10 @@
         grid = cus * 1;
         if (n_in != 19 || ws_size < WS_END) fprintf(stderr, "unexpected n_in %d / ws %zu\n", n_in, ws_size);
     }
-    (void)hipMemsetAsync((unsigned char*)d_ws + WS_BAR, 0, XCD_BAR_WORDS * 4, stream);
+    (void)hipMemsetAsync((unsigned char*)d_ws + WS_BAR, 0, 16384, stream);
     Args a{};
-    for (int i = 0; i < 19; ++i) a.in[i] = (const float*)d_in[i];
-    a.out = (float*)d_out; a.ws = (unsigned char*)d_ws; a.ph_lo = 0; a.ph_hi = 1000;
+    for (int i = 0; i < 19; ++i) a.in[i] = (const GAS float*)d_in[i];
+    a.out = (GAS float*)d_out; a.ws = (GAS unsigned char*)d_ws; a.ph_lo = 0; a.ph_hi = 1000;
     void* args[] = {&a};
     hipError_t e = hipLaunchCooperativeKernel((const void*)hymba_fwd, dim3(grid), dim3(512), args, LDS_BYTES, stream);
     if (e != hipSuccess) fprintf(stderr, "cooperative launch failed: %s (grid %d)\n", hipGetErrorString(e), grid);
```

After: 2.367 ms. -5.3%, faster.
